# Performance work log

Measured on AMD Instinct MI355X. Metric: run time of the kernel, lower is better.

The kernel has to match this reference:

```python
"""Hybrid parallel-branch autoregressive decoder trunk (DEPTH layers + final RMSNorm).

Per layer l:
  x = x + 0.5 * SwiGLU_1(RMSNorm(x))                       (macaron half-step 1)
  h = RMSNorm(x); z = h @ W_in  (one combined projection, columns partitioned)
  yA = mLSTM matrix memory   (4 heads x 256, chunkwise-parallel, stabilised)
  yB = MoBA block-sparse attention (8 heads x 128, NoPE, top-3 past blocks + own block)
  yC = conv1d(4) + RG-LRU recurrence, times GeLU gate branch (8 channel blocks x 128)
  x = x + W_out( sum_b sigmoid(g_b) * (y_b @ W_up_b) )     (per-channel gates from z)
  x = x + 0.5 * SwiGLU_2(RMSNorm(x))                       (macaron half-step 2)
out = RMSNorm_final(x)
Input x: (BATCH, SEQ, D_MODEL) float32. Output: (BATCH, SEQ, D_MODEL).
"""
import jax
import jax.numpy as jnp
from jax import lax
import numpy as np

D_MODEL = 2048
BATCH = 1
SEQ = 8192
DEPTH = 4

MLSTM_WIDTH = D_MODEL // 2
MLSTM_HEADS = 4
MLSTM_HEAD_DIM = MLSTM_WIDTH // MLSTM_HEADS
MLSTM_CHUNK = 64
MOBA_WIDTH = D_MODEL // 2
MOBA_HEADS = 8
MOBA_BLOCK = 256
MOBA_TOPK = 3
MOBA_QCHUNK = 64
LRU_WIDTH = D_MODEL // 2
LRU_BLOCKS = 8
LRU_BLOCK_DIM = LRU_WIDTH // LRU_BLOCKS
LRU_CONV = 4
LRU_C = 8.0
D_FF = ((8 * D_MODEL // 3 + 127) // 128) * 128
EPS = 1e-6
IN_SPLITS = (MLSTM_WIDTH, MLSTM_WIDTH, MLSTM_WIDTH, MLSTM_WIDTH, MLSTM_HEADS, MLSTM_HEADS, MOBA_WIDTH, MOBA_WIDTH, MOBA_WIDTH, LRU_WIDTH, LRU_WIDTH, D_MODEL, D_MODEL, D_MODEL)
N_IN = sum(IN_SPLITS)


def rms_norm(x, g):
    xf = x.astype(jnp.float32)
    y = xf * lax.rsqrt(jnp.mean(xf * xf, axis=-1, keepdims=True) + EPS)
    return (y * g.astype(jnp.float32)).astype(x.dtype)


def swiglu(h, w_gate, w_up, w_down):
    return (jax.nn.silu(h @ w_gate) * (h @ w_up)) @ w_down


def to_heads(t, n_heads):
    b, s, w = t.shape
    return t.reshape(b, s, n_heads, w // n_heads).transpose(0, 2, 1, 3)


def from_heads(t):
    b, h, s, d = t.shape
    return t.transpose(0, 2, 1, 3).reshape(b, s, h * d)


def mlstm_chunkwise(q, k, v, i_pre, log_f):
    b, h, s, d = q.shape
    nc = s // MLSTM_CHUNK

    def to_chunks(t):
        return jnp.moveaxis(t.reshape(b, h, nc, MLSTM_CHUNK, *t.shape[3:]), 2, 0)

    causal = jnp.tril(jnp.ones((MLSTM_CHUNK, MLSTM_CHUNK), dtype=bool))

    def step(carry, inp):
        c_state, n_state, m_state = carry
        qc, kc, vc, ic, fc = inp
        bcum = jnp.cumsum(fc, axis=-1)
        d_intra = jnp.where(causal, bcum[..., :, None] - bcum[..., None, :] + ic[..., None, :], -jnp.inf)
        d_inter = bcum + m_state[..., None]
        m_t = jnp.maximum(jnp.max(d_intra, axis=-1), d_inter)
        w_intra = jnp.exp(d_intra - m_t[..., None])
        w_inter = jnp.exp(d_inter - m_t)
        sc = jnp.einsum('bhtd,bhsd->bhts', qc, kc) * w_intra
        num = jnp.einsum('bhts,bhsd->bhtd', sc, vc) + w_inter[..., None] * jnp.einsum('bhtk,bhvk->bhtv', qc, c_state)
        den = jnp.sum(sc, axis=-1) + w_inter * jnp.einsum('bhtk,bhk->bht', qc, n_state)
        h_out = num / jnp.maximum(jnp.abs(den), jnp.exp(-m_t))[..., None]
        b_last = bcum[..., -1]
        g = b_last[..., None] - bcum + ic
        m_new = jnp.maximum(b_last + m_state, jnp.max(g, axis=-1))
        decay = jnp.exp(b_last + m_state - m_new)
        w = jnp.exp(g - m_new[..., None])
        c_new = decay[..., None, None] * c_state + jnp.einsum('bhs,bhsv,bhsk->bhvk', w, vc, kc)
        n_new = decay[..., None] * n_state + jnp.einsum('bhs,bhsk->bhk', w, kc)
        return (c_new, n_new, m_new), h_out

    init = (jnp.zeros((b, h, d, d), jnp.float32), jnp.zeros((b, h, d), jnp.float32), jnp.zeros((b, h), jnp.float32))
    _, hs = lax.scan(step, init, (to_chunks(q), to_chunks(k), to_chunks(v), to_chunks(i_pre), to_chunks(log_f)))
    return jnp.moveaxis(hs, 0, 2).reshape(b, h, s, d)


def mlstm_branch(q, k, v, o_pre, i_pre, f_pre, b_i, b_f, head_gain):
    f32 = jnp.float32
    qh = to_heads(q.astype(f32), MLSTM_HEADS)
    kh = to_heads(k.astype(f32), MLSTM_HEADS) * (MLSTM_HEAD_DIM ** -0.5)
    vh = to_heads(v.astype(f32), MLSTM_HEADS)
    ig = (i_pre.astype(f32) + b_i.astype(f32)).transpose(0, 2, 1)
    lf = jax.nn.log_sigmoid(f_pre.astype(f32) + b_f.astype(f32)).transpose(0, 2, 1)
    hh = mlstm_chunkwise(qh, kh, vh, ig, lf)
    hh = hh * lax.rsqrt(jnp.mean(hh * hh, axis=-1, keepdims=True) + EPS)
    hh = from_heads(hh) * head_gain.astype(f32)
    return (jax.nn.sigmoid(o_pre.astype(f32)) * hh).astype(q.dtype)


def moba_attention(q, k, v):
    f32 = jnp.float32
    b, h, s, d = q.shape
    n_blk = -(-s // MOBA_BLOCK)
    s_pad = n_blk * MOBA_BLOCK
    pad = ((0, 0), (0, 0), (0, s_pad - s), (0, 0))
    q, k, v = jnp.pad(q, pad), jnp.pad(k, pad), jnp.pad(v, pad)
    kb = k.reshape(b, h, n_blk, MOBA_BLOCK, d)
    vb = v.reshape(b, h, n_blk, MOBA_BLOCK, d)
    k_mean = jnp.mean(kb.astype(f32), axis=3)
    q_blk = jnp.arange(s_pad) // MOBA_BLOCK
    past = jnp.arange(n_blk)[None, :] < q_blk[:, None]
    gate = jnp.einsum('bhtd,bhnd->bhtn', q.astype(f32), k_mean)
    gate = jnp.where(past, gate, -jnp.inf)
    top_k = min(MOBA_TOPK, n_blk)
    _, sel = lax.top_k(gate, top_k)
    sel_valid = sel < q_blk[None, None, :, None]
    scale = d ** -0.5
    bi = jnp.arange(b)[:, None, None, None]
    hi = jnp.arange(h)[None, :, None, None]

    def one_block(c):
        start = c * MOBA_QCHUNK
        qc = lax.dynamic_slice_in_dim(q, start, MOBA_QCHUNK, axis=2)
        sc = lax.dynamic_slice_in_dim(sel, start, MOBA_QCHUNK, axis=2)
        ok = lax.dynamic_slice_in_dim(sel_valid, start, MOBA_QCHUNK, axis=2)
        k_sel = kb[bi, hi, sc]
        v_sel = vb[bi, hi, sc]
        s_sel = jnp.einsum('bhqd,bhqnkd->bhqnk', qc, k_sel).astype(f32) * scale
        s_sel = jnp.where(ok[..., None], s_sel, -jnp.inf).reshape(b, h, MOBA_QCHUNK, top_k * MOBA_BLOCK)
        own = start // MOBA_BLOCK
        k_own = lax.dynamic_index_in_dim(kb, own, axis=2, keepdims=False)
        v_own = lax.dynamic_index_in_dim(vb, own, axis=2, keepdims=False)
        s_own = jnp.einsum('bhqd,bhkd->bhqk', qc, k_own).astype(f32) * scale
        q_pos = start + jnp.arange(MOBA_QCHUNK)
        k_pos = own * MOBA_BLOCK + jnp.arange(MOBA_BLOCK)
        s_own = jnp.where(k_pos[None, :] <= q_pos[:, None], s_own, -jnp.inf)
        p = jax.nn.softmax(jnp.concatenate([s_sel, s_own], axis=-1), axis=-1).astype(v.dtype)
        p_sel = p[..., :top_k * MOBA_BLOCK].reshape(b, h, MOBA_QCHUNK, top_k, MOBA_BLOCK)
        p_own = p[..., top_k * MOBA_BLOCK:]
        return jnp.einsum('bhqnk,bhqnkd->bhqd', p_sel, v_sel) + jnp.einsum('bhqk,bhkd->bhqd', p_own, v_own)

    out = lax.map(one_block, jnp.arange(s_pad // MOBA_QCHUNK))
    out = jnp.moveaxis(out, 0, 2).reshape(b, h, s_pad, d)
    return out[:, :, :s]


def moba_branch(q, k, v):
    return from_heads(moba_attention(to_heads(q, MOBA_HEADS), to_heads(k, MOBA_HEADS), to_heads(v, MOBA_HEADS)))


def linear_recurrence_combine(e1, e2):
    a1, b1 = e1
    a2, b2 = e2
    return a1 * a2, a2 * b1 + b2


def rglru_branch(xr, gate, conv_w, conv_b, w_a, b_a, w_x, b_x, lam):
    f32 = jnp.float32
    b, s, c = xr.shape
    xc = lax.conv_general_dilated(xr, conv_w[:, None, :], window_strides=(1,), padding=[(LRU_CONV - 1, 0)], dimension_numbers=('NWC', 'WIO', 'NWC'), feature_group_count=c) + conv_b

    def block_diag(t, w, bias):
        return jnp.einsum('bsnc,ncd->bsnd', t.reshape(b, s, LRU_BLOCKS, LRU_BLOCK_DIM), w).reshape(b, s, c) + bias

    r = jax.nn.sigmoid(block_diag(xc, w_a, b_a).astype(f32))
    i = jax.nn.sigmoid(block_diag(xc, w_x, b_x).astype(f32))
    log_a = -LRU_C * r * jax.nn.softplus(-lam.astype(f32))
    a = jnp.exp(log_a)
    u = jnp.sqrt(-jnp.expm1(2.0 * log_a)) * (i * xc.astype(f32))
    _, hseq = lax.associative_scan(linear_recurrence_combine, (a, u), axis=1)
    return (hseq * jax.nn.gelu(gate.astype(f32))).astype(xr.dtype)


def setup_inputs(seed: int = 0) -> dict:
    key = jax.random.key(seed)
    ks = iter(jax.random.split(key, 40))
    f32 = jnp.float32
    L = DEPTH

    def nrm(shape, fan_in):
        return jax.random.normal(next(ks), shape, f32) * (fan_in ** -0.5)

    def gain(shape):
        return 1.0 + 0.01 * jax.random.normal(next(ks), shape, f32)

    def small(shape, scale=0.01):
        return scale * jax.random.normal(next(ks), shape, f32)

    x = jax.random.normal(next(ks), (BATCH, SEQ, D_MODEL), f32)
    ffn1_norm = gain((L, D_MODEL))
    ffn1_w_gate = nrm((L, D_MODEL, D_FF), D_MODEL)
    ffn1_w_up = nrm((L, D_MODEL, D_FF), D_MODEL)
    ffn1_w_down = nrm((L, D_FF, D_MODEL), D_FF)
    mix_norm = gain((L, D_MODEL))
    w_in = nrm((L, D_MODEL, N_IN), D_MODEL)
    mlstm_b_i = small((L, MLSTM_HEADS), 0.1)
    mlstm_b_f = jnp.linspace(3.0, 6.0, MLSTM_HEADS, dtype=f32)[None, :] + small((L, MLSTM_HEADS), 0.1)
    mlstm_head_norm = gain((L, MLSTM_WIDTH))
    lru_conv_w = nrm((L, LRU_CONV, LRU_WIDTH), LRU_CONV)
    lru_conv_b = small((L, LRU_WIDTH))
    lru_w_a = nrm((L, LRU_BLOCKS, LRU_BLOCK_DIM, LRU_BLOCK_DIM), LRU_BLOCK_DIM)
    lru_b_a = small((L, LRU_WIDTH))
    lru_w_x = nrm((L, LRU_BLOCKS, LRU_BLOCK_DIM, LRU_BLOCK_DIM), LRU_BLOCK_DIM)
    lru_b_x = small((L, LRU_WIDTH))
    a0 = jax.random.uniform(next(ks), (L, LRU_WIDTH), f32, 0.9, 0.999)
    p0 = a0 ** (1.0 / LRU_C)
    lru_lambda = jnp.log(p0) - jnp.log1p(-p0)
    w_up_a = nrm((L, MLSTM_WIDTH, D_MODEL), MLSTM_WIDTH)
    w_up_b = nrm((L, MOBA_WIDTH, D_MODEL), MOBA_WIDTH)
    w_up_c = nrm((L, LRU_WIDTH, D_MODEL), LRU_WIDTH)
    w_out = nrm((L, D_MODEL, D_MODEL), D_MODEL)
    ffn2_norm = gain((L, D_MODEL))
    ffn2_w_gate = nrm((L, D_MODEL, D_FF), D_MODEL)
    ffn2_w_up = nrm((L, D_MODEL, D_FF), D_MODEL)
    ffn2_w_down = nrm((L, D_FF, D_MODEL), D_FF)
    final_norm = gain((D_MODEL,))
    return {'x': x, 'ffn1_norm': ffn1_norm, 'ffn1_w_gate': ffn1_w_gate, 'ffn1_w_up': ffn1_w_up, 'ffn1_w_down': ffn1_w_down,
            'mix_norm': mix_norm, 'w_in': w_in, 'mlstm_b_i': mlstm_b_i, 'mlstm_b_f': mlstm_b_f, 'mlstm_head_norm': mlstm_head_norm,
            'lru_conv_w': lru_conv_w, 'lru_conv_b': lru_conv_b, 'lru_w_a': lru_w_a, 'lru_b_a': lru_b_a, 'lru_w_x': lru_w_x,
            'lru_b_x': lru_b_x, 'lru_lambda': lru_lambda, 'w_up_a': w_up_a, 'w_up_b': w_up_b, 'w_up_c': w_up_c, 'w_out': w_out,
            'ffn2_norm': ffn2_norm, 'ffn2_w_gate': ffn2_w_gate, 'ffn2_w_up': ffn2_w_up, 'ffn2_w_down': ffn2_w_down,
            'final_norm': final_norm}


def reference(x, ffn1_norm, ffn1_w_gate, ffn1_w_up, ffn1_w_down, mix_norm, w_in, mlstm_b_i, mlstm_b_f, mlstm_head_norm,
              lru_conv_w, lru_conv_b, lru_w_a, lru_b_a, lru_w_x, lru_b_x, lru_lambda, w_up_a, w_up_b, w_up_c, w_out,
              ffn2_norm, ffn2_w_gate, ffn2_w_up, ffn2_w_down, final_norm):
    split_points = np.cumsum(np.array(IN_SPLITS))[:-1].tolist()
    for l in range(DEPTH):
        x = x + 0.5 * swiglu(rms_norm(x, ffn1_norm[l]), ffn1_w_gate[l], ffn1_w_up[l], ffn1_w_down[l])
        h = rms_norm(x, mix_norm[l])
        z = h @ w_in[l]
        (aq, ak, av, ao, ai, af, bq, bk, bv, cx, cg, ga, gb, gc) = jnp.split(z, split_points, axis=-1)
        y_a = mlstm_branch(aq, ak, av, ao, ai, af, mlstm_b_i[l], mlstm_b_f[l], mlstm_head_norm[l]) @ w_up_a[l]
        y_b = moba_branch(bq, bk, bv) @ w_up_b[l]
        y_c = rglru_branch(cx, cg, lru_conv_w[l], lru_conv_b[l], lru_w_a[l], lru_b_a[l], lru_w_x[l], lru_b_x[l], lru_lambda[l]) @ w_up_c[l]
        merged = jax.nn.sigmoid(ga) * y_a + jax.nn.sigmoid(gb) * y_b + jax.nn.sigmoid(gc) * y_c
        x = x + merged @ w_out[l]
        x = x + 0.5 * swiglu(rms_norm(x, ffn2_norm[l]), ffn2_w_gate[l], ffn2_w_up[l], ffn2_w_down[l])
    return rms_norm(x, final_norm)
```

## Files before the change

kernel.hip:

```cpp
#include <hip/hip_runtime.h>
#include <cstdio>
#include <cstdint>
#include <cstring>
#define LAS __attribute__((address_space(3)))
typedef unsigned short bf16;
constexpr int T_SEQ = 8192, DM = 2048, DFF = 5504, NLAYER = 4;
constexpr int NGU = 2 * DFF;
constexpr int NZ = 13312;
constexpr int NZP = 15616;
constexpr int NZT = 2048;
constexpr int Z_AQ = 0, Z_AK = 1024, Z_AO = 2048, Z_BQ = 3072, Z_BK = 4096, Z_CX = 5120, Z_CG = 6144, Z_GA = 7168, Z_GB = 9216, Z_GC = 11264;
constexpr int ZT_AV = 0, ZT_BV = 1024;
constexpr float RMS_EPS = 1e-6f;
__device__ __forceinline__ float bf2f(unsigned short b) { return __uint_as_float(((unsigned)b) << 16); }
__device__ __forceinline__ unsigned short f2bf(float f) { unsigned u = __float_as_uint(f); return (unsigned short)((u + 0x7fffu + ((u >> 16) & 1u)) >> 16); }
__device__ __forceinline__ float sigmoidf_(float x) { return 1.f / (1.f + __expf(-x)); }
__device__ __forceinline__ float lo_bf(unsigned w) { return __uint_as_float(w << 16); }
__device__ __forceinline__ float hi_bf(unsigned w) { return __uint_as_float(w & 0xffff0000u); }
__device__ __forceinline__ int win_src_col(int n) {
    if (n < 2048) return n;
    if (n < 3072) return 3072 + (n - 2048);
    if (n < 5120) return n + 1032;
    if (n < 13312) return n + 2056;
    if (n < 13320) return 4096 + (n - 13312);
    if (n < 13568) return -1;
    if (n < 14592) return 2048 + (n - 13568);
    return 6152 + (n - 14592);
}
#define MIX_LRU 1
#define MIX_ML 1
#define MIX_MOBA 1
namespace pg8 {
#define PG8_LAS __attribute__((address_space(3)))
typedef unsigned short bf16_t;
typedef short bf16x8 __attribute__((ext_vector_type(8)));
typedef float f32x4 __attribute__((ext_vector_type(4)));
typedef unsigned u32x4 __attribute__((ext_vector_type(4)));
constexpr int BM = 256, BK = 64, HALF = 128, HTB = HALF * BK * 2  , STAGE_BYTES = 8 * HTB, NXCD = 8, WGM = 8;

__host__ __device__ __forceinline__ int lds_byte(int r, int c) { const int st = (r >> 4) * 2 + (c >> 5), rr = r & 15, cc = c & 31, ob = rr * 64 + cc * 2; return st * 1024 + (ob ^ (((ob >> 9) & 1) << 5)); }
__host__ __device__ __forceinline__ void stage_rc(int b, int& R, int& C) { const int st = b / 1024, sb = b % 1024, swz = sb ^ (((sb >> 9) & 1) << 5); R = (st >> 1) * 16 + swz / 64; C = (st & 1) * 32 + (swz % 64) / 2; }
__host__ __device__ __forceinline__ int perm32(int rho) { const int n = rho >> 4, i = rho & 15; return 8 * (i >> 2) + 4 * n + (i & 3); }

struct Unit { int pm, pn, aux; };
struct Gemm { const bf16_t* A; const bf16_t* Bt; int M, N, K; };

struct StaticOrder {
    int nM, nN, nwg, G, c;
    __host__ __device__ void init(int M, int N, int G_, int c_) { nM = M / BM; nN = N / BM; nwg = nM * nN; G = G_; c = c_; }
    __host__ __device__ __forceinline__ bool next(int i, Unit& u) const {
        const long L = (long)i * G + c; if (L >= nwg) return false;
        int wgid = (int)L; { const int q = nwg / NXCD, r = nwg % NXCD, xcd = wgid % NXCD, off = wgid / NXCD; wgid = (xcd < r ? xcd * (q + 1) : r * (q + 1) + (xcd - r) * q) + off; }
        const int nig = WGM * nN, gid = wgid / nig, fm = gid * WGM, gsz = (nM - fm) < WGM ? (nM - fm) : WGM;
        u.pm = fm + ((wgid % nig) % gsz); u.pn = (wgid % nig) / gsz; u.aux = 0; return true;
    }
    __device__ __forceinline__ void bases(const Gemm& g, const Unit& u, size_t tstep, const char*& a, const char*& b) const { a = (const char*)g.A + (size_t)u.pm * tstep; b = (const char*)g.Bt + (size_t)u.pn * tstep; }
    __device__ __forceinline__ void a_ready(const Unit&) const {}
    __device__ __forceinline__ void done(const Unit&) const {}
};
__device__ __forceinline__ unsigned cvt_pk_bf16(float lo, float hi) { unsigned r; asm volatile("v_cvt_pk_bf16_f32 %0, %1, %2" : "=v"(r) : "v"(lo), "v"(hi)); return r; }
typedef float f32x2 __attribute__((ext_vector_type(2)));
typedef unsigned u32x2 __attribute__((ext_vector_type(2)));
__device__ __forceinline__ float fast_sigmoid(float x) { return __builtin_amdgcn_rcpf(1.f + __expf(-x)); }
__device__ __forceinline__ void row_rstd8(const PG8_LAS float* tab, int rloc, float (&rs)[2][4]) {
#pragma unroll
    for (int ai = 0; ai < 2; ++ai)
#pragma unroll
        for (int m = 0; m < 4; ++m) rs[ai][m] = tab[rloc + ai * HALF + m * 16];
}
__device__ __forceinline__ void rstd_table(const float* SSQ, PG8_LAS float* tab, int panel, int tid) {
    asm volatile("" : "+v"(tid));
    const float* p = SSQ + ((size_t)panel * BM + (tid >> 1)) * 32 + (tid & 1) * 16; float t = 0.f;
#pragma unroll
    for (int q = 0; q < 4; ++q) { const f32x4 a = *(const f32x4*)(p + 4 * q); t += (a[0] + a[1]) + (a[2] + a[3]); }
    t += __shfl_xor(t, 1);
    if ((tid & 1) == 0) tab[tid >> 1] = __builtin_amdgcn_rsqf(t * (1.f / 2048.f) + 1e-6f);
    asm volatile("s_waitcnt lgkmcnt(0)" ::: "memory"); __builtin_amdgcn_s_barrier(); asm volatile("" ::: "memory");
}
struct EpiSwiGLU {
    static constexpr bool PERM = true, AFTER_DRAIN = false;
    bf16_t* O; const float* SSQ; const PG8_LAS float* tab; int ldc; int panel;
    __device__ __forceinline__ void operator()(const f32x4 (&acc)[2][2][4][2], const Unit& u, int wr, int wc, int fr, int fq) const {
        const int row0 = u.pm * BM + wr * 64 + fr, col0 = u.pn * HALF + wc * 32 + 8 * fq;
        float rs[2][4]; row_rstd8(tab, wr * 64 + fr, rs);
#pragma unroll
        for (int ai = 0; ai < 2; ++ai)
#pragma unroll
            for (int m = 0; m < 4; ++m) { bf16_t* rowp = O + (size_t)(row0 + ai * HALF + m * 16) * ldc + col0;
                const f32x2 r2 = (f32x2){rs[ai][m], rs[ai][m]}; f32x2 h2[4];
#pragma unroll
                for (int n = 0; n < 2; ++n)
#pragma unroll
                    for (int q = 0; q < 2; ++q) { const f32x2 g = (f32x2){acc[ai][0][m][n][2 * q], acc[ai][0][m][n][2 * q + 1]} * r2, up = (f32x2){acc[ai][1][m][n][2 * q], acc[ai][1][m][n][2 * q + 1]} * r2;
                        const f32x2 t = g * (-1.4426950408889634f); f32x2 d; d.x = __builtin_amdgcn_exp2f(t.x); d.y = __builtin_amdgcn_exp2f(t.y); d = d + 1.0f;
                        f32x2 rc; rc.x = __builtin_amdgcn_rcpf(d.x); rc.y = __builtin_amdgcn_rcpf(d.y); h2[n * 2 + q] = (g * up) * rc; }
                u32x4 w; w.x = cvt_pk_bf16(h2[0].x, h2[0].y); w.y = cvt_pk_bf16(h2[1].x, h2[1].y); w.z = cvt_pk_bf16(h2[2].x, h2[2].y); w.w = cvt_pk_bf16(h2[3].x, h2[3].y);
                *(u32x4*)rowp = w; }
    }
};
struct EpiResAdd {
    static constexpr bool PERM = false, AFTER_DRAIN = false;
    float* X; bf16_t* XB; float* SSQ; int ldc; float alpha;
    __device__ __forceinline__ void operator()(const f32x4 (&acc)[2][2][4][2], const Unit& u, int wr, int wc, int fr, int fq) const {
        const int row0 = u.pm * BM + wr * 64 + fr, col0 = u.pn * BM + wc * 32 + 4 * fq;
        u32x2 xv[3][4];
#define RA_LOAD(rg, b) do { const bf16_t* rp_ = XB + (size_t)(row0 + ((rg) >> 2) * HALF + ((rg) & 3) * 16) * ldc + col0; \
            xv[b][0] = *(const u32x2*)(rp_); xv[b][1] = *(const u32x2*)(rp_ + 16); xv[b][2] = *(const u32x2*)(rp_ + HALF); xv[b][3] = *(const u32x2*)(rp_ + HALF + 16); } while (0)
        RA_LOAD(0, 0); RA_LOAD(1, 1);
#pragma unroll
        for (int rg = 0; rg < 8; ++rg) { const int ai = rg >> 2, m = rg & 3;
            if (rg + 2 < 8) RA_LOAD(rg + 2, (rg + 2) % 3);
            const size_t row = (size_t)(row0 + ai * HALF + m * 16); bf16_t* rowb = XB + row * ldc + col0; float ss = 0.f;
#pragma unroll
            for (int bj = 0; bj < 2; ++bj)
#pragma unroll
                for (int n = 0; n < 2; ++n) { const u32x2 o = xv[rg % 3][bj * 2 + n]; const f32x4 p = acc[ai][bj][m][n] * alpha;
                    u32x2 w; w.x = cvt_pk_bf16(__uint_as_float(o.x << 16) + p[0], __uint_as_float(o.x & 0xffff0000u) + p[1]); w.y = cvt_pk_bf16(__uint_as_float(o.y << 16) + p[2], __uint_as_float(o.y & 0xffff0000u) + p[3]);
                    *(u32x2*)(rowb + bj * HALF + n * 16) = w;
                    const float r0 = __uint_as_float(w.x << 16), r1 = __uint_as_float(w.x & 0xffff0000u), r2 = __uint_as_float(w.y << 16), r3 = __uint_as_float(w.y & 0xffff0000u);
                    ss += (r0 * r0 + r1 * r1) + (r2 * r2 + r3 * r3); }
            ss += __shfl_xor(ss, 16); ss += __shfl_xor(ss, 32);
            if (fq == 0) SSQ[row * 32 + u.pn * 4 + wc] = ss; }
#undef RA_LOAD
    }
};
struct EpiZ {
    static constexpr bool PERM = true, AFTER_DRAIN = false;
    bf16_t* Z; float* G; bf16_t* ZT; const float* SSQ; const PG8_LAS float* tab; int ldz; int ldt; int panel; int pad;
    __device__ __forceinline__ void operator()(const f32x4 (&acc)[2][2][4][2], const Unit& u, int wr, int wc, int fr, int fq) const {
        const int row0 = u.pm * BM + wr * 64 + fr;
        if (u.aux == 0) {
            float rs[2][4]; row_rstd8(tab, wr * 64 + fr, rs);
            const int col0 = u.pn * BM + wc * 64 + 8 * fq;
#pragma unroll
            for (int ai = 0; ai < 2; ++ai)
#pragma unroll
                for (int m = 0; m < 4; ++m) { bf16_t* rowp = Z + (size_t)(row0 + ai * HALF + m * 16) * ldz + col0; const float r = rs[ai][m];
#pragma unroll
                    for (int bj = 0; bj < 2; ++bj) { const f32x4 v0 = acc[ai][bj][m][0] * r, v1 = acc[ai][bj][m][1] * r;
                        u32x4 w; w.x = cvt_pk_bf16(v0[0], v0[1]); w.y = cvt_pk_bf16(v0[2], v0[3]); w.z = cvt_pk_bf16(v1[0], v1[1]); w.w = cvt_pk_bf16(v1[2], v1[3]);
                        *(u32x4*)(rowp + bj * 32) = w; } }
        } else if (u.aux == 1) {
            float rs[2][4]; row_rstd8(tab, wr * 64 + fr, rs);
            if (wc == 0 && fq == 0) {
#pragma unroll
                for (int ai = 0; ai < 2; ++ai)
#pragma unroll
                    for (int m = 0; m < 4; ++m) { float* gp = G + (size_t)(row0 + ai * HALF + m * 16) * 8;
                        *(f32x4*)gp = acc[ai][0][m][0] * rs[ai][m]; *(f32x4*)(gp + 4) = acc[ai][0][m][1] * rs[ai][m]; } }
        } else {
            const int tb = u.pn * BM + wc * 32 + 8 * fq; float rt[16];
#pragma unroll
            for (int j = 0; j < 16; ++j) rt[j] = tab[wc * 32 + 8 * fq + 128 * (j >> 3) + (j & 7)];
            const int col0 = tb;
#pragma unroll
            for (int ai = 0; ai < 2; ++ai)
#pragma unroll
                for (int m = 0; m < 4; ++m) { bf16_t* rowp = ZT + (size_t)(row0 + ai * HALF + m * 16) * ldt + col0;
#pragma unroll
                    for (int bj = 0; bj < 2; ++bj) { const f32x4 v0 = acc[ai][bj][m][0], v1 = acc[ai][bj][m][1];
                        u32x4 w; w.x = cvt_pk_bf16(v0[0] * rt[8 * bj], v0[1] * rt[8 * bj + 1]); w.y = cvt_pk_bf16(v0[2] * rt[8 * bj + 2], v0[3] * rt[8 * bj + 3]);
                        w.z = cvt_pk_bf16(v1[0] * rt[8 * bj + 4], v1[1] * rt[8 * bj + 5]); w.w = cvt_pk_bf16(v1[2] * rt[8 * bj + 6], v1[3] * rt[8 * bj + 7]);
                        *(u32x4*)(rowp + bj * HALF) = w; } }
        }
    }
};
struct ZOrder : StaticOrder {
    __device__ __forceinline__ bool next(int i, Unit& u) const {
        if (!StaticOrder::next(i, u)) return false;
        const int v = u.pn;
        if (v < 52) u.aux = 0; else if (v == 52) u.aux = 1; else { u.aux = 2; u.pn = u.pm; u.pm = v - 53; }
        return true;
    }
    __device__ __forceinline__ void bases(const Gemm& g, const Unit& u, size_t tstep, const char*& a, const char*& b) const {
        if (u.aux == 2) { a = (const char*)g.Bt + (size_t)(53 + u.pm) * tstep; b = (const char*)g.A + (size_t)u.pn * tstep; }
        else { a = (const char*)g.A + (size_t)u.pm * tstep; b = (const char*)g.Bt + (size_t)u.pn * tstep; }
    }
};
struct EpiMerge {
    static constexpr bool PERM = true, AFTER_DRAIN = false;
    bf16_t* MG; const bf16_t* Zg; int ldm; int ldz; int gstride; int pad;
    __device__ __forceinline__ void operator()(const f32x4 (&acc)[2][2][4][2], const Unit& u, int wr, int wc, int fr, int fq) const {
        const int row0 = u.pm * BM + wr * 64 + fr, col0 = u.pn * BM + wc * 32 + 8 * fq; const bool first = (u.aux == 0); const bf16_t* zg = Zg + (size_t)u.aux * gstride;
#pragma unroll
        for (int ai = 0; ai < 2; ++ai)
#pragma unroll
            for (int m = 0; m < 4; ++m) { const size_t r = (size_t)(row0 + ai * HALF + m * 16);
#pragma unroll
                for (int bj = 0; bj < 2; ++bj) { const int c = col0 + bj * HALF;
                    const u32x4 gz = *(const u32x4*)(zg + r * ldz + c);
                    u32x4 old = (u32x4){0u, 0u, 0u, 0u}; if (!first) old = *(const u32x4*)(MG + r * ldm + c);
                    float o[8];
#pragma unroll
                    for (int j = 0; j < 4; ++j) { const unsigned gw = gz[j], ow = old[j];
                        const float g0 = __uint_as_float(gw << 16), g1 = __uint_as_float(gw & 0xffff0000u), o0 = __uint_as_float(ow << 16), o1 = __uint_as_float(ow & 0xffff0000u);
                        const float a0 = acc[ai][bj][m][j >> 1][(j & 1) * 2], a1 = acc[ai][bj][m][j >> 1][(j & 1) * 2 + 1];
                        o[2 * j] = o0 + fast_sigmoid(g0) * a0; o[2 * j + 1] = o1 + fast_sigmoid(g1) * a1; }
                    u32x4 w; w.x = cvt_pk_bf16(o[0], o[1]); w.y = cvt_pk_bf16(o[2], o[3]); w.z = cvt_pk_bf16(o[4], o[5]); w.w = cvt_pk_bf16(o[6], o[7]);
                    *(u32x4*)(MG + r * ldm + c) = w; } }
    }
};
struct MergeOrder : StaticOrder {
    size_t astride, bstride;
    __device__ __forceinline__ bool next(int i, Unit& u) const { if (!StaticOrder::next(i / 3, u)) return false; u.aux = i % 3; return true; }
    __device__ __forceinline__ void bases(const Gemm& g, const Unit& u, size_t tstep, const char*& a, const char*& b) const {
        a = (const char*)(g.A + (size_t)u.aux * astride) + (size_t)u.pm * tstep; b = (const char*)(g.Bt + (size_t)u.aux * bstride) + (size_t)u.pn * tstep; }
};
template <class Epi, class Sched, bool ALIGN_EPI = false, bool SP2 = false>
__device__ __forceinline__ void gemm_phase(PG8_LAS unsigned char* lds, const Gemm g, const Sched& S, const Epi& E) {
    int tid_ = threadIdx.x; asm volatile("" : "+v"(tid_));
    const int tid = tid_, wid = __builtin_amdgcn_readfirstlane(tid >> 6), lane = tid & 63, wr = wid >> 2, wc = wid & 3, fr = lane & 15, fq = lane >> 4;
    const int K = g.K, nt = K / BK;
    unsigned voffA[2], voffB[2];
#pragma unroll
    for (int i = 0; i < 2; ++i) { int R, C; stage_rc(tid * 16 + i * 8192, R, C); const int Rb = Epi::PERM ? ((R & ~31) + perm32(R & 31)) : R;
        voffA[i] = (unsigned)(R * K + C) * 2u; voffB[i] = (unsigned)(Rb * K + C) * 2u; }
    const size_t kstep = (size_t)(BK * 2);
    const size_t hstep = (size_t)HALF * K * 2;
    const size_t tstep = 2 * hstep;
    const unsigned ldsw = (unsigned)wid * 1024u;
    const int aoff = lds_byte(wr * 64 + fr, fq * 8), boff = lds_byte(wc * 32 + fr, fq * 8);
#define PG8_SA(b, h) (((b) * 2 + (h)) * HTB)
#define PG8_SB(b, h) ((4 + (b) * 2 + (h)) * HTB)
#define PG8_STAGE(bufoff, gbase, voff) do { _Pragma("unroll") for (int _i = 0; _i < 2; ++_i) \
        __builtin_amdgcn_global_load_lds((const unsigned*)((const char*)(gbase) + (voff)[_i]), (PG8_LAS unsigned*)(lds + (bufoff) + ldsw + _i * 8192), 16, 0, 0); } while (0)
#define PG8_LDA(dst, b, h) do { _Pragma("unroll") for (int m = 0; m < 4; ++m) _Pragma("unroll") for (int k = 0; k < 2; ++k) dst[m][k] = *(const PG8_LAS bf16x8*)(lds + PG8_SA(b, h) + aoff + m * 2048 + k * 1024); } while (0)
#define PG8_LDB(dst, b, h) do { _Pragma("unroll") for (int n = 0; n < 2; ++n) _Pragma("unroll") for (int k = 0; k < 2; ++k) dst[n][k] = *(const PG8_LAS bf16x8*)(lds + PG8_SB(b, h) + boff + n * 2048 + k * 1024); } while (0)
#define PG8_MMA(ai, bj, At, Bt) do { __builtin_amdgcn_s_setprio(1); _Pragma("unroll") for (int m = 0; m < 4; ++m) _Pragma("unroll") for (int n = 0; n < 2; ++n) _Pragma("unroll") for (int k = 0; k < 2; ++k) \
        acc[ai][bj][m][n] = __builtin_amdgcn_mfma_f32_16x16x32_bf16(Bt[n][k], At[m][k], acc[ai][bj][m][n], 0, 0, 0); __builtin_amdgcn_s_setprio(0); } while (0)
#define PG8_WAIT_V(n) asm volatile("s_waitcnt vmcnt(" #n ")" ::: "memory")
#define PG8_WAIT_L(n) asm volatile("s_waitcnt lgkmcnt(" #n ")" ::: "memory")
#define PG8_BAR __builtin_amdgcn_s_barrier()
#define PG8_SCHED __builtin_amdgcn_sched_barrier(0)
    Unit cur, nxt; int ui = 0;
    if (!S.next(0, cur)) return;
    f32x4 acc[2][2][4][2];
#pragma unroll
    for (int a = 0; a < 2; ++a)
#pragma unroll
        for (int b = 0; b < 2; ++b)
#pragma unroll
            for (int m = 0; m < 4; ++m)
#pragma unroll
                for (int n = 0; n < 2; ++n) acc[a][b][m][n] = (f32x4){0.f, 0.f, 0.f, 0.f};
    bf16x8 At[4][2], B0[2][2], B1[2][2];
    const char* cA; const char* cB; S.bases(g, cur, tstep, cA, cB);
    S.a_ready(cur);
    if constexpr (SP2) {
        PG8_STAGE(PG8_SB(0, 0), cB, voffB); PG8_STAGE(PG8_SB(0, 1), cB + hstep, voffB); PG8_STAGE(PG8_SA(0, 0), cA, voffA); PG8_STAGE(PG8_SA(0, 1), cA + hstep, voffA);
        if (wr == 1) PG8_BAR;
        PG8_WAIT_V(2); PG8_BAR;
        PG8_STAGE(PG8_SB(1, 0), cB + kstep, voffB); PG8_STAGE(PG8_SA(1, 0), cA + kstep, voffA); PG8_STAGE(PG8_SB(1, 1), cB + hstep + kstep, voffB);
        PG8_WAIT_V(6); PG8_BAR;
    } else {
        PG8_STAGE(PG8_SB(0, 0), cB, voffB); PG8_STAGE(PG8_SA(0, 0), cA, voffA); PG8_STAGE(PG8_SB(0, 1), cB + hstep, voffB); PG8_STAGE(PG8_SA(0, 1), cA + hstep, voffA);
        if (wr == 1) PG8_BAR;
        PG8_WAIT_V(4); PG8_BAR;
        PG8_STAGE(PG8_SB(1, 0), cB + kstep, voffB); PG8_STAGE(PG8_SA(1, 0), cA + kstep, voffA); PG8_STAGE(PG8_SB(1, 1), cB + hstep + kstep, voffB);
        PG8_WAIT_V(6); PG8_BAR;
    }
    for (;;) {
        const bool has_next = S.next(ui + 1, nxt);
        const char* nA = cA; const char* nB = cB; if (has_next) S.bases(g, nxt, tstep, nA, nB);
        for (int t = 0; t < nt; t += 2) {
            const bool last = (t == nt - 2);
            const char* a1 = cA + (size_t)(t + 1) * kstep;
            const char* a2 = last ? nA : cA + (size_t)(t + 2) * kstep; const char* b2 = last ? nB : cB + (size_t)(t + 2) * kstep;
            const char* a3 = a2 + kstep; const char* b3 = b2 + kstep;
            if (last && has_next) S.a_ready(nxt);
            if constexpr (SP2) {
            PG8_LDB(B0, 0, 0); PG8_LDB(B1, 0, 1); PG8_SCHED; PG8_LDA(At, 0, 0); PG8_STAGE(PG8_SA(1, 1), a1 + hstep, voffA);
            PG8_WAIT_V(8); PG8_WAIT_L(0); PG8_BAR; PG8_MMA(0, 0, At, B0); PG8_MMA(0, 1, At, B1); PG8_BAR; PG8_SCHED;
            PG8_LDA(At, 0, 1); PG8_STAGE(PG8_SB(0, 0), b2, voffB); PG8_STAGE(PG8_SB(0, 1), b2 + hstep, voffB); PG8_STAGE(PG8_SA(0, 0), a2, voffA);
            PG8_WAIT_V(8); PG8_WAIT_L(0); PG8_BAR; PG8_MMA(1, 0, At, B0); PG8_MMA(1, 1, At, B1); PG8_BAR; PG8_SCHED;
            PG8_LDB(B0, 1, 0); PG8_LDB(B1, 1, 1); PG8_SCHED; PG8_LDA(At, 1, 0); PG8_STAGE(PG8_SA(0, 1), a2 + hstep, voffA);
            PG8_WAIT_V(8); PG8_WAIT_L(0); PG8_BAR; PG8_MMA(0, 0, At, B0); PG8_MMA(0, 1, At, B1); PG8_BAR; PG8_SCHED;
            PG8_LDA(At, 1, 1); PG8_STAGE(PG8_SB(1, 0), b3, voffB); PG8_STAGE(PG8_SB(1, 1), b3 + hstep, voffB); PG8_STAGE(PG8_SA(1, 0), a3, voffA);
            PG8_WAIT_V(8); PG8_WAIT_L(0); PG8_BAR; PG8_MMA(1, 0, At, B0); PG8_MMA(1, 1, At, B1); PG8_BAR; PG8_SCHED;
            } else {
            PG8_LDB(B0, 0, 0); PG8_SCHED; PG8_LDA(At, 0, 0); PG8_STAGE(PG8_SA(1, 1), a1 + hstep, voffA);
            PG8_WAIT_L(8); PG8_BAR; PG8_WAIT_L(0); PG8_MMA(0, 0, At, B0); PG8_BAR; PG8_SCHED;
            PG8_LDB(B1, 0, 1); PG8_STAGE(PG8_SB(0, 0), b2, voffB);
            PG8_BAR; PG8_WAIT_L(0); PG8_MMA(0, 1, At, B1); PG8_BAR;
            PG8_LDA(At, 0, 1); PG8_STAGE(PG8_SA(0, 0), a2, voffA);
            PG8_BAR; PG8_WAIT_L(0); PG8_MMA(1, 0, At, B0); PG8_BAR; PG8_SCHED;
            PG8_STAGE(PG8_SB(0, 1), b2 + hstep, voffB);
            PG8_WAIT_V(6); PG8_BAR; PG8_MMA(1, 1, At, B1); PG8_BAR;
            PG8_LDB(B0, 1, 0); PG8_SCHED; PG8_LDA(At, 1, 0); PG8_STAGE(PG8_SA(0, 1), a2 + hstep, voffA);
            PG8_WAIT_L(8); PG8_BAR; PG8_WAIT_L(0); PG8_MMA(0, 0, At, B0); PG8_BAR; PG8_SCHED;
            PG8_LDB(B1, 1, 1); PG8_STAGE(PG8_SB(1, 0), b3, voffB);
            PG8_BAR; PG8_WAIT_L(0); PG8_MMA(0, 1, At, B1); PG8_BAR;
            PG8_LDA(At, 1, 1); PG8_STAGE(PG8_SA(1, 0), a3, voffA);
            PG8_BAR; PG8_WAIT_L(0); PG8_MMA(1, 0, At, B0); PG8_BAR; PG8_SCHED;
            PG8_STAGE(PG8_SB(1, 1), b3 + hstep, voffB);
            PG8_WAIT_V(6); PG8_BAR; PG8_MMA(1, 1, At, B1); PG8_BAR;
            }
        }
        if constexpr (ALIGN_EPI) { if (wr == 0) PG8_BAR; }
        if constexpr (!Epi::AFTER_DRAIN) { E(acc, cur, wr, wc, fr, fq); S.done(cur); }
        if (!has_next) break;
#pragma unroll
        for (int a = 0; a < 2; ++a)
#pragma unroll
            for (int b = 0; b < 2; ++b)
#pragma unroll
                for (int m = 0; m < 4; ++m)
#pragma unroll
                    for (int n = 0; n < 2; ++n) acc[a][b][m][n] = (f32x4){0.f, 0.f, 0.f, 0.f};
        cur = nxt; cA = nA; cB = nB; ++ui;
        if constexpr (ALIGN_EPI) { if (wr == 1) PG8_BAR; }
    }
    PG8_WAIT_V(0);
    if constexpr (!ALIGN_EPI) { if (wr == 0) PG8_BAR; }
    PG8_BAR;
    if constexpr (Epi::AFTER_DRAIN) { E.fused(acc, cur, wr, wc, fr, fq, lds, wid, lane); S.done(cur); }
#undef PG8_SA
#undef PG8_SB
#undef PG8_STAGE
#undef PG8_LDA
#undef PG8_LDB
#undef PG8_MMA
#undef PG8_WAIT_V
#undef PG8_WAIT_L
#undef PG8_BAR
#undef PG8_SCHED
}
}
#define XB_TMO      128
#define XB_XCNT(j)  (256  + 64 * (j))
#define XB_XSUB(j)  (1280 + 64 * (j))
#define XB_XGEN(j)  (2304 + 64 * (j))
#define XB_TOP      3328
#define XB_TOPGEN   3392
#define XCD_BAR_WORDS 3456
#define XB_SPIN_CAP (1u << 18)

__device__ __forceinline__ unsigned xb_ld(unsigned* p)              { return __hip_atomic_load(p, __ATOMIC_RELAXED, __HIP_MEMORY_SCOPE_AGENT); }
__device__ __forceinline__ unsigned xb_add(unsigned* p, unsigned v) { return __hip_atomic_fetch_add(p, v, __ATOMIC_RELAXED, __HIP_MEMORY_SCOPE_AGENT); }
__device__ __forceinline__ unsigned xb_xcc_id() { return (unsigned)__builtin_amdgcn_s_getreg((3 << 11) | 20) & 0xFu; }
#define XB_SPIN(cond, bar) do { unsigned _sp = 0; while (cond) { __builtin_amdgcn_s_sleep(1); \
    if ((++_sp & 255u) == 0u) { if (xb_ld(&(bar)[XB_TMO])) break; if (_sp > XB_SPIN_CAP) { atomicAdd(&(bar)[XB_TMO], 1u); break; } } } } while (0)

struct XcdBarrier {
    unsigned* bar; unsigned x;
    volatile LAS unsigned* st;
};

__device__ __forceinline__ XcdBarrier xcd_barrier_post(unsigned* bar, volatile LAS unsigned* st) {
    XcdBarrier b; b.bar = bar; b.x = xb_xcc_id(); b.st = st;
    if (threadIdx.x == 0) (void)xb_add(&bar[XB_XCNT(b.x)], 1u);
    return b;
}
__device__ __forceinline__ void xcd_barrier_complete(unsigned* bar, unsigned x, unsigned& nloc, unsigned& nx) {
    const unsigned G = gridDim.x * gridDim.y * gridDim.z;
    unsigned sum, cnt, mine, sp = 0u;
    for (;;) {
        sum = 0u; cnt = 0u; mine = 0u;
#pragma unroll
        for (unsigned j = 0; j < 16; ++j) { const unsigned c = xb_ld(&bar[XB_XCNT(j)]); sum += c; cnt += (c > 0u) ? 1u : 0u; mine = (j == x) ? c : mine; }
        if (sum == G) break;
        __builtin_amdgcn_s_sleep(1);
        if ((++sp & 255u) == 0u) { if (xb_ld(&bar[XB_TMO])) break; if (sp > XB_SPIN_CAP) { atomicAdd(&bar[XB_TMO], 1u); break; } }
    }
    nloc = mine > 0u ? mine : 1u; nx = cnt > 0u ? cnt : 1u;
}

__device__ __forceinline__ void xcd_barrier(const XcdBarrier& b) {
    asm volatile("s_waitcnt vmcnt(0)" ::: "memory");
    __syncthreads();
    if (threadIdx.x == 0) {
        unsigned* bar = b.bar;
        __builtin_amdgcn_s_waitcnt(0);
        unsigned nloc = b.st[0], nx = b.st[1];
        if (nloc == 0u) { xcd_barrier_complete(bar, b.x, nloc, nx); b.st[0] = nloc; b.st[1] = nx; }
        const unsigned old = xb_add(&bar[XB_XSUB(b.x)], 1u);
        const unsigned gen = old / nloc;
        if (old + 1u == (gen + 1u) * nloc) {
            __builtin_amdgcn_fence(__ATOMIC_RELEASE, "agent");
            asm volatile("s_waitcnt vmcnt(0)" ::: "memory");
            const unsigned og = xb_add(&bar[XB_TOP], 1u);
            const unsigned tg = og / nx;
            if (og + 1u == (tg + 1u) * nx) xb_add(&bar[XB_TOPGEN], 1u);
            else XB_SPIN(xb_ld(&bar[XB_TOPGEN]) == tg, bar);
            __builtin_amdgcn_fence(__ATOMIC_ACQUIRE, "agent");
            xb_add(&bar[XB_XGEN(b.x)], 1u);
            asm volatile("s_waitcnt vmcnt(0)" ::: "memory");
        } else {
            XB_SPIN(xb_ld(&bar[XB_XGEN(b.x)]) == gen, bar);
            __builtin_amdgcn_fence(__ATOMIC_ACQUIRE, "agent");
            asm volatile("s_waitcnt vmcnt(0)" ::: "memory");
        }
    }
    __syncthreads();
}
constexpr size_t MiB = 1u << 20;
constexpr size_t SZ_WGU = (size_t)NGU * DM * 2, SZ_WD = (size_t)DM * DFF * 2, SZ_WIN = (size_t)NZP * DM * 2, SZ_WUP = (size_t)DM * 1024 * 2, SZ_WOUT = (size_t)DM * DM * 2, SZ_LRUW = (size_t)8 * 256 * 128 * 2;
constexpr size_t LW_GU1 = 0, LW_D1 = LW_GU1 + SZ_WGU, LW_IN = LW_D1 + SZ_WD, LW_UPA = LW_IN + SZ_WIN, LW_UPB = LW_UPA + SZ_WUP, LW_UPC = LW_UPB + SZ_WUP, LW_OUT = LW_UPC + SZ_WUP,
                 LW_GU2 = LW_OUT + SZ_WOUT, LW_D2 = LW_GU2 + SZ_WGU, LW_LRU = LW_D2 + SZ_WD, LW_END = LW_LRU + SZ_LRUW;
constexpr size_t LW_STRIDE = (LW_END + MiB - 1) / MiB * MiB;
constexpr size_t SZ_Y = (size_t)T_SEQ * 1024 * 2;
constexpr size_t WS_CTL = 0, CTL_BYTES = 2 * MiB, WS_W = CTL_BYTES, WS_X = WS_W + NLAYER * LW_STRIDE, WS_HN = WS_X + (size_t)T_SEQ * DM * 4, WS_HID = WS_HN + (size_t)T_SEQ * DM * 2,
                 WS_Z = WS_HID + (size_t)T_SEQ * DFF * 2, WS_ZT = WS_Z + (size_t)T_SEQ * NZ * 2, WS_G = WS_ZT + (size_t)NZT * T_SEQ * 2, WS_YA = WS_G + 1 * MiB, WS_YB = WS_YA + SZ_Y, WS_YC = WS_YB + SZ_Y,
                 WS_MG = WS_YC + SZ_Y, WS_SCR = WS_MG + (size_t)T_SEQ * DM * 2;
constexpr size_t SC_XC = 0, SC_LA = SC_XC + (size_t)T_SEQ * 1024 * 4, SC_LU = SC_LA + (size_t)T_SEQ * 1024 * 4, SC_MLA = SC_LU + (size_t)T_SEQ * 1024 * 4, SC_MLM = SC_MLA + 1 * MiB, SC_MLF = SC_MLM + 1 * MiB,
                 SC_KM = SC_MLF + 1 * MiB, SC_CARRY = SC_KM + 1 * MiB, SC_AKT = SC_CARRY + 1 * MiB, SC_LST = SC_AKT + (size_t)1024 * T_SEQ * 2, SC_CST = SC_LST + (size_t)64 * 4 * 65536 * 4, SC_NL = SC_CST + (size_t)64 * 4 * 65536 * 2,
                 SC_NST = SC_NL + 1 * MiB, SC_BG = SC_NST + 1 * MiB, SC_MST = SC_BG + 1 * MiB, SC_SEL = SC_MST + 1 * MiB, SC_PLSE = SC_SEL + 1 * MiB, SC_PO = SC_PLSE + 1 * MiB, SC_SSQ = SC_PO + (size_t)T_SEQ * 8 * 3 * 128 * 2, SC_END = SC_SSQ + 1 * MiB;
constexpr size_t WS_END = WS_SCR + SC_END;
constexpr int CW_BAR = 1024, MAX_LAUNCH = 96, CW_Q = 512;
constexpr int LDS_STAGE = 131072, LDS_MISC = LDS_STAGE, LDS_BYTES = 147456;

#include <hip/hip_runtime.h>
__device__ __forceinline__ unsigned pk_bf16(float lo, float hi) { unsigned r; asm volatile("v_cvt_pk_bf16_f32 %0, %1, %2" : "=v"(r) : "v"(lo), "v"(hi)); return r; }
struct PItem { int l, hf, p_lo, p_hi; };
constexpr int MAX_ITEMS = 48;
struct MegaArgs { const float* in[26]; float* out; unsigned char* ws; int n_items, do_pro, do_fin, li; PItem items[MAX_ITEMS]; };
__device__ __forceinline__ float wave_sum(float v) {
#pragma unroll
    for (int o = 1; o < 64; o <<= 1) v += __shfl_xor(v, o);
    return v;
}
constexpr int CT_GU = (NGU / 64) * (DM / 64), CT_D = (DM / 64) * (DFF / 64), CT_IN = (NZP / 64) * (DM / 64), CT_UP = (DM / 64) * (1024 / 64), CT_OUT = (DM / 64) * (DM / 64), CT_LRU = 8 * 4 * 2;
constexpr int CT_LAYER = 2 * CT_GU + 2 * CT_D + CT_IN + 3 * CT_UP + CT_OUT + CT_LRU;
typedef float f32x4w __attribute__((ext_vector_type(4)));
typedef unsigned u32x4w __attribute__((ext_vector_type(4)));
struct ConvTile { const float* sp; const float* gs; bf16* dp; int K, Nsrc; float sc, gm; };
template <class KA> __device__ __forceinline__ ConvTile conv_desc(KA a, int gidx, int lane) {
    const int l = gidx / CT_LAYER; int r = gidx - l * CT_LAYER; unsigned char* lw = a->ws + WS_W + (size_t)l * LW_STRIDE;
    const float* s0; const float* s1 = nullptr; const float* gs = nullptr; bf16* dst; int K, Nsrc, mode = 0, ntn;
    if (r < CT_GU) { gs = a->in[1] + (size_t)l * DM; s0 = a->in[2] + (size_t)l * DM * DFF; s1 = a->in[3] + (size_t)l * DM * DFF; dst = (bf16*)(lw + LW_GU1); K = DM; Nsrc = DFF; mode = 1; ntn = NGU / 64; }
    else if ((r -= CT_GU) < CT_D) { s0 = a->in[4] + (size_t)l * DFF * DM; dst = (bf16*)(lw + LW_D1); K = DFF; Nsrc = DM; ntn = DM / 64; }
    else if ((r -= CT_D) < CT_IN) { gs = a->in[5] + (size_t)l * DM; s0 = a->in[6] + (size_t)l * DM * 15368; dst = (bf16*)(lw + LW_IN); K = DM; Nsrc = 15368; mode = 2; ntn = NZP / 64; }
    else if ((r -= CT_IN) < CT_LRU) { const int blk = r >> 3; r &= 7; s0 = a->in[12] + ((size_t)l * 8 + blk) * 128 * 128; s1 = a->in[14] + ((size_t)l * 8 + blk) * 128 * 128; dst = (bf16*)(lw + LW_LRU) + (size_t)blk * 256 * 128; K = 128; Nsrc = 128; mode = 3; ntn = 4; }
    else if ((r -= CT_LRU) < 3 * CT_UP) { const int b = r / CT_UP; r -= b * CT_UP; s0 = (b == 0 ? a->in[17] : (b == 1 ? a->in[18] : a->in[19])) + (size_t)l * 1024 * DM; dst = (bf16*)(lw + LW_UPA + (size_t)b * SZ_WUP); K = 1024; Nsrc = DM; ntn = DM / 64; }
    else if ((r -= 3 * CT_UP) < CT_OUT) { s0 = a->in[20] + (size_t)l * DM * DM; dst = (bf16*)(lw + LW_OUT); K = DM; Nsrc = DM; ntn = DM / 64; }
    else if ((r -= CT_OUT) < CT_GU) { gs = a->in[21] + (size_t)l * DM; s0 = a->in[22] + (size_t)l * DM * DFF; s1 = a->in[23] + (size_t)l * DM * DFF; dst = (bf16*)(lw + LW_GU2); K = DM; Nsrc = DFF; mode = 1; ntn = NGU / 64; }
    else { r -= CT_GU; s0 = a->in[24] + (size_t)l * DFF * DM; dst = (bf16*)(lw + LW_D2); K = DFF; Nsrc = DM; ntn = DM / 64; }
    int nti, kti; if (mode == 1 || mode == 2) { const int grp = r >> 7, w = r & 127; kti = w >> 2; nti = grp * 4 + (w & 3); } else { nti = r % ntn; kti = r / ntn; }
    const int n0 = nti * 64, k0 = kti * 64, n = n0 + (lane & 15) * 4; const float* src = s0; int col = n; float sc = 1.f;
    if (mode == 1) { const int b = (n >> 7) & 1; col = ((n >> 8) << 7) | (n & 127); src = b ? s1 : s0; }
    else if (mode == 2) { int nl = n; if (n < NZ) { const int p_ = n & 255; nl = (n & ~255) + 64 * ((p_ >> 5) & 3) + 32 * (p_ >> 7) + (p_ & 31); }
        col = win_src_col(nl); if (nl >= Z_AK && nl < Z_AO) sc = 0.0625f; }
    else if (mode == 3) { src = (n & 128) ? s1 : s0; col = n & 127; }
    if (col < 0) { sc = 0.f; col = 0; }
    ConvTile t; t.sp = src + (size_t)(k0 + (lane >> 4)) * Nsrc + col; t.gs = (gs ? gs : a->in[1]) + k0 % DM + (lane >> 4); t.gm = gs ? 1.f : 0.f; t.dp = dst + (size_t)n0 * K + k0; t.K = K; t.Nsrc = Nsrc; t.sc = sc; return t;
}
__device__ __forceinline__ void conv_load(const ConvTile& t, f32x4w (&v)[16], float (&g)[16]) {
#pragma unroll
    for (int i = 0; i < 16; ++i) g[i] = t.gs[4 * i];
#pragma unroll
    for (int i = 0; i < 16; ++i) g[i] = (g[i] * t.gm + (1.f - t.gm)) * t.sc;
#pragma unroll
    for (int i = 0; i < 16; ++i) v[i] = __builtin_nontemporal_load((const f32x4w*)(t.sp + (size_t)(4 * i) * t.Nsrc));
}
__device__ __forceinline__ void conv_finish(const ConvTile& t, const f32x4w (&v)[16], const float (&gg)[16], LAS unsigned short* tl, int lane) {
    const int nl = (lane & 15) * 4;
#pragma unroll
    for (int i = 0; i < 16; ++i) { const float g = gg[i];
        LAS unsigned* w = (LAS unsigned*)(tl + (4 * i + (lane >> 4)) * 66 + nl); w[0] = pk_bf16(v[i][0] * g, v[i][1] * g); w[1] = pk_bf16(v[i][2] * g, v[i][3] * g); }
    asm volatile("s_waitcnt lgkmcnt(0)" ::: "memory");
    const int kc = (lane & 7) * 8;
#pragma unroll
    for (int q = 0; q < 8; ++q) { const int r = 8 * q + (lane >> 3); unsigned w[4];
#pragma unroll
        for (int e = 0; e < 4; ++e) w[e] = (unsigned)tl[(kc + 2 * e) * 66 + r] | ((unsigned)tl[(kc + 2 * e + 1) * 66 + r] << 16);
        __builtin_nontemporal_store((u32x4w){w[0], w[1], w[2], w[3]}, (u32x4w*)(t.dp + (size_t)r * t.K + kc)); }
    asm volatile("s_waitcnt lgkmcnt(0)" ::: "memory");
}
template <class KA> __device__ __forceinline__ void convert_range(KA a, LAS unsigned char* lds, int t_lo, int t_hi, int rank, int nrank) {
    int tid_ = threadIdx.x; asm volatile("" : "+v"(tid_));
    const int lane = tid_ & 63, wave = __builtin_amdgcn_readfirstlane(tid_ >> 6); LAS unsigned short* tl = (LAS unsigned short*)(lds + wave * 16384);
    const int stride = nrank * 8; int it = t_lo + rank * 8 + wave;
    if (it >= t_hi) return;
    f32x4w va[16], vb[16]; float ga[16], gb[16];
    ConvTile ta = conv_desc(a, it, lane), tb = ta; conv_load(ta, va, ga);
    for (;;) {
        const bool nb = (it + stride) < t_hi; if (nb) { tb = conv_desc(a, it + stride, lane); conv_load(tb, vb, gb); }
        conv_finish(ta, va, ga, tl, lane);
        if (!nb) break;
        const bool na = (it + 2 * stride) < t_hi; if (na) { ta = conv_desc(a, it + 2 * stride, lane); conv_load(ta, va, ga); }
        conv_finish(tb, vb, gb, tl, lane);
        if (!na) break;
        it += 2 * stride;
    }
}
constexpr int CVT_PRO = 8704, CVT_GU = 9600, CVT_Z = 7400, CVT_TOTAL = NLAYER * CT_LAYER;
__host__ __device__ constexpr int cvt_slot_lo(int q) { return CVT_PRO + (q / 3) * (2 * CVT_GU + CVT_Z) + (q % 3 == 0 ? 0 : (q % 3 == 1 ? CVT_GU : CVT_GU + CVT_Z)); }
__host__ __device__ constexpr int cvt_slot_hi(int q) { return cvt_slot_lo(q) + (q % 3 == 1 ? CVT_Z : CVT_GU); }
__host__ __device__ constexpr int cvt_need_before(int q) {
    return (q / 3) * CT_LAYER + (q % 3 == 0 ? CT_GU + CT_D + CT_IN : (q % 3 == 1 ? CT_GU + CT_D + CT_IN + CT_LRU + 3 * CT_UP + CT_OUT + CT_GU : CT_LAYER + ((q / 3) + 1 < NLAYER ? CT_GU : 0))); }
__host__ __device__ constexpr bool cvt_schedule_ok() { if (CVT_PRO < CT_GU) return false; for (int q = 0; q < 3 * NLAYER; ++q) { const int hi = cvt_slot_hi(q) < CVT_TOTAL ? cvt_slot_hi(q) : CVT_TOTAL; if (hi < cvt_need_before(q)) return false; } return cvt_slot_hi(3 * NLAYER - 1) >= CVT_TOTAL; }
static_assert(cvt_schedule_ok(), "conversion schedule: a weight matrix would be read before it is converted");
__device__ __forceinline__ void phase_xinit(const float* x, float* X, bf16* XB, float* SSQ) {
    int tid_ = threadIdx.x; asm volatile("" : "+v"(tid_));
    const int lane = tid_ & 63, gw = blockIdx.x * 8 + (tid_ >> 6), nw = gridDim.x * 8;
    for (int row = gw; row < T_SEQ; row += nw) {
        const float4* xr = (const float4*)(x + (size_t)row * DM) + lane;
        float4 v[8]; float ss = 0.f;
#pragma unroll
        for (int j = 0; j < 8; ++j) v[j] = xr[64 * j];
#pragma unroll
        for (int j = 0; j < 8; ++j) { const unsigned w0 = pk_bf16(v[j].x, v[j].y), w1 = pk_bf16(v[j].z, v[j].w); ((uint2*)(XB + (size_t)row * DM))[lane + 64 * j] = make_uint2(w0, w1);
            const float r0 = lo_bf(w0), r1 = hi_bf(w0), r2 = lo_bf(w1), r3 = hi_bf(w1); ss += (r0 * r0 + r1 * r1) + (r2 * r2 + r3 * r3); }
        ss = wave_sum(ss);
        if (lane < 32) SSQ[(size_t)row * 32 + lane] = (lane == 0) ? ss : 0.f;
    }
}
__device__ __forceinline__ void phase_final(const bf16* XB, const float* g, float* out) {
    int tid_ = threadIdx.x; asm volatile("" : "+v"(tid_));
    const int lane = tid_ & 63, gw = blockIdx.x * 8 + (tid_ >> 6), nw = gridDim.x * 8;
    for (int row = gw; row < T_SEQ; row += nw) {
        const uint4* xr = (const uint4*)(XB + (size_t)row * DM) + lane;
        uint4 w[4]; float ss = 0.f;
#pragma unroll
        for (int j = 0; j < 4; ++j) w[j] = xr[64 * j];
#pragma unroll
        for (int j = 0; j < 4; ++j) { const float a0 = lo_bf(w[j].x), a1 = hi_bf(w[j].x), a2 = lo_bf(w[j].y), a3 = hi_bf(w[j].y), a4 = lo_bf(w[j].z), a5 = hi_bf(w[j].z), a6 = lo_bf(w[j].w), a7 = hi_bf(w[j].w);
            ss += (a0 * a0 + a1 * a1) + (a2 * a2 + a3 * a3) + (a4 * a4 + a5 * a5) + (a6 * a6 + a7 * a7); }
        const float rstd = rsqrtf(wave_sum(ss) * (1.f / DM) + RMS_EPS);
#pragma unroll
        for (int j = 0; j < 4; ++j) { const float4 g0 = *(const float4*)(g + 512 * j + 8 * lane), g1 = *(const float4*)(g + 512 * j + 8 * lane + 4); float* o = out + (size_t)row * DM + 512 * j + 8 * lane;
            *(float4*)o = make_float4(lo_bf(w[j].x) * rstd * g0.x, hi_bf(w[j].x) * rstd * g0.y, lo_bf(w[j].y) * rstd * g0.z, hi_bf(w[j].y) * rstd * g0.w);
            *(float4*)(o + 4) = make_float4(lo_bf(w[j].z) * rstd * g1.x, hi_bf(w[j].z) * rstd * g1.y, lo_bf(w[j].w) * rstd * g1.z, hi_bf(w[j].w) * rstd * g1.w); }
    }
}
__device__ __forceinline__ void phase_norm(const float* src, const float* g, bf16* obf, float* of32, float* xcopy) {
    int tid_ = threadIdx.x; asm volatile("" : "+v"(tid_));
    const int lane = tid_ & 63, gw = blockIdx.x * 8 + (tid_ >> 6), nw = gridDim.x * 8;
    const float4* gr = (const float4*)g + lane;
    for (int row = gw; row < T_SEQ; row += nw) {
        const float4* xr = (const float4*)(src + (size_t)row * DM) + lane;
        float4 v[8]; float ss = 0.f;
#pragma unroll
        for (int j = 0; j < 8; ++j) { v[j] = xr[64 * j]; ss += v[j].x * v[j].x + v[j].y * v[j].y + v[j].z * v[j].z + v[j].w * v[j].w; }
        const float rstd = rsqrtf(wave_sum(ss) * (1.f / DM) + RMS_EPS);
        if (xcopy) {
#pragma unroll
            for (int j = 0; j < 8; ++j) ((float4*)(xcopy + (size_t)row * DM))[lane + 64 * j] = v[j]; }
#pragma unroll
        for (int j = 0; j < 8; ++j) { const float4 gg = gr[64 * j]; const float a = v[j].x * rstd * gg.x, b = v[j].y * rstd * gg.y, c = v[j].z * rstd * gg.z, d = v[j].w * rstd * gg.w;
            if (of32) ((float4*)(of32 + (size_t)row * DM))[lane + 64 * j] = make_float4(a, b, c, d);
            else ((uint2*)(obf + (size_t)row * DM))[lane + 64 * j] = make_uint2((unsigned)f2bf(a) | ((unsigned)f2bf(b) << 16), (unsigned)f2bf(c) | ((unsigned)f2bf(d) << 16)); }
    }
}
typedef short bf16x8 __attribute__((ext_vector_type(8)));
typedef short bf16x4 __attribute__((ext_vector_type(4)));
typedef float f32x16 __attribute__((ext_vector_type(16)));
typedef float f32x4v __attribute__((ext_vector_type(4)));
typedef unsigned u32x4v __attribute__((ext_vector_type(4)));
#define MFMA32(a, b, c) __builtin_amdgcn_mfma_f32_32x32x16_bf16((a), (b), (c), 0, 0, 0)
__device__ __forceinline__ bf16x8 pack8(const float* v) { typedef unsigned u32x4_ __attribute__((ext_vector_type(4))); u32x4_ w; w.x = pk_bf16(v[0], v[1]); w.y = pk_bf16(v[2], v[3]); w.z = pk_bf16(v[4], v[5]); w.w = pk_bf16(v[6], v[7]); return __builtin_bit_cast(bf16x8, w); }
__device__ __forceinline__ float gelu_tanh_f(float x) { const float u = 0.7978845608028654f * (x + 0.044715f * x * x * x); const float th = 1.f - 2.f / (1.f + __expf(2.f * u)); return 0.5f * x * (1.f + th); }
__device__ __forceinline__ int kperm(int r) { return (r & 0x13) | ((r & 4) << 1) | ((r & 8) >> 1); }
__device__ __forceinline__ float neg_expm1_small(float x, float a_half) {
    const float p = -x * (1.f + x * (0.5f + x * (0.16666667f + x * (0.041666668f + x * (0.0083333338f + x * 0.0013888889f)))));
    return (x > -0.25f) ? p : (1.f - a_half * a_half);
}
#define LRU_BAR() do { asm volatile("s_waitcnt vmcnt(0) lgkmcnt(0)" ::: "memory"); __builtin_amdgcn_s_barrier(); asm volatile("" ::: "memory"); } while (0)
template <int PASS> __device__ __forceinline__ void lru_pass(const bf16* Z, const bf16* LW, const float* cw_g, const float* cb_g, const float* b_a, const float* b_x, const float* lam,
                                                              float2* CARRY, bf16* YC, LAS unsigned char* lds) {
    int tid_ = threadIdx.x; asm volatile("" : "+v"(tid_));
    const int tid = tid_, lane = tid & 63, wave = __builtin_amdgcn_readfirstlane(tid >> 6), r = lane & 31, hh = lane >> 5, jt = wave & 3, th = wave >> 2;
    LAS unsigned short* RAW = (LAS unsigned short*)lds; LAS unsigned char* XC = lds + 36864; LAS unsigned short* GT = (LAS unsigned short*)(lds + 69632);
    LAS float* xcomp = (LAS float*)(lds + LDS_MISC + 1024);
    for (int u = blockIdx.x; u < 512; u += gridDim.x) {
        const int R = u >> 3, blk = u & 7, tok0 = R * 128, dd = 32 * jt + r, d = blk * 128 + dd;
        LRU_BAR();
        { int t_ = tid; asm volatile("" : "+v"(t_));
#pragma unroll
          for (int i = 0; i < 5; ++i) { const int idx = t_ + 512 * i; if (idx < 131 * 16) { const int row = idx >> 4, c = idx & 15, t = tok0 - 3 + row; u32x4v v = (u32x4v){0u, 0u, 0u, 0u};
              if (t >= 0) v = *(const u32x4v*)(Z + (size_t)t * NZ + Z_CX + blk * 128 + c * 8); *(LAS u32x4v*)(RAW + row * 128 + c * 8) = v; } }
          if (PASS == 2) {
#pragma unroll
              for (int i = 0; i < 4; ++i) { const int idx = t_ + 512 * i, row = idx >> 4, c = idx & 15; *(LAS u32x4v*)(GT + row * 128 + c * 8) = *(const u32x4v*)(Z + (size_t)(tok0 + row) * NZ + Z_CG + blk * 128 + c * 8); } } }
        const bf16* wt = LW + (size_t)blk * 256 * 128;
        bf16x8 ba[8], bx[8];
#pragma unroll
        for (int s = 0; s < 8; ++s) { ba[s] = *(const bf16x8*)(wt + (size_t)dd * 128 + 16 * s + 8 * hh); bx[s] = *(const bf16x8*)(wt + (size_t)(128 + dd) * 128 + 16 * s + 8 * hh); }
        const float bav = b_a[d], bxv = b_x[d], sp8 = 8.f * log1pf(expf(-lam[d]));
        const float w0 = cw_g[d], w1 = cw_g[1024 + d], w2 = cw_g[2048 + d], w3 = cw_g[3072 + d], wb = cb_g[d];
        float hc = 0.f;
        if (PASS == 2) { for (int q0 = 0; q0 < R; q0 += 8) { float2 cc[8];
#pragma unroll
                for (int j = 0; j < 8; ++j) cc[j] = (q0 + j < R) ? CARRY[(size_t)(q0 + j) * 1024 + d] : make_float2(1.f, 0.f);
#pragma unroll
                for (int j = 0; j < 8; ++j) hc = hc * cc[j].x + cc[j].y; } }
        LRU_BAR();
        { const int c8 = tid & 15; const float* cwp = cw_g + blk * 128 + c8 * 8; float cw[4][8], cbv[8];
#pragma unroll
          for (int jj = 0; jj < 4; ++jj) { const float4 q0 = *(const float4*)(cwp + jj * 1024), q1 = *(const float4*)(cwp + jj * 1024 + 4); cw[jj][0] = q0.x; cw[jj][1] = q0.y; cw[jj][2] = q0.z; cw[jj][3] = q0.w; cw[jj][4] = q1.x; cw[jj][5] = q1.y; cw[jj][6] = q1.z; cw[jj][7] = q1.w; }
          { const float4 q0 = *(const float4*)(cb_g + blk * 128 + c8 * 8), q1 = *(const float4*)(cb_g + blk * 128 + c8 * 8 + 4); cbv[0] = q0.x; cbv[1] = q0.y; cbv[2] = q0.z; cbv[3] = q0.w; cbv[4] = q1.x; cbv[5] = q1.y; cbv[6] = q1.z; cbv[7] = q1.w; }
#pragma unroll
          for (int i = 0; i < 4; ++i) { const int t = (tid >> 4) + 32 * i; float xv[8];
#pragma unroll
              for (int e = 0; e < 8; ++e) xv[e] = cbv[e];
#pragma unroll
              for (int jj = 0; jj < 4; ++jj) { const u32x4v raw = *(const LAS u32x4v*)(RAW + (t + jj) * 128 + c8 * 8);
                  xv[0] += cw[jj][0] * lo_bf(raw[0]); xv[1] += cw[jj][1] * hi_bf(raw[0]); xv[2] += cw[jj][2] * lo_bf(raw[1]); xv[3] += cw[jj][3] * hi_bf(raw[1]);
                  xv[4] += cw[jj][4] * lo_bf(raw[2]); xv[5] += cw[jj][5] * hi_bf(raw[2]); xv[6] += cw[jj][6] * lo_bf(raw[3]); xv[7] += cw[jj][7] * hi_bf(raw[3]); }
              *(LAS bf16x8*)(XC + t * 256 + ((c8 ^ (t & 15)) << 4)) = pack8(xv); } }
        LRU_BAR();
        float av[2][16], uv[2][16]; float Aw = 1.f, Hw = 0.f;
        float Ag[2][4], Hg[2][4], Ap[2][4], Hp[2][4];
#pragma unroll
        for (int tt = 0; tt < 2; ++tt) {
            const int tl0 = 64 * th + 32 * tt;
            f32x16 accA, accX;
#pragma unroll
            for (int i = 0; i < 16; ++i) { accA[i] = 0.f; accX[i] = 0.f; }
#pragma unroll
            for (int s = 0; s < 8; ++s) { const bf16x8 af = *(const LAS bf16x8*)(XC + (tl0 + r) * 256 + (((2 * s + hh) ^ (r & 15)) << 4)); accA = MFMA32(af, ba[s], accA); accX = MFMA32(af, bx[s], accX); }
#pragma unroll
            for (int gq = 0; gq < 4; ++gq) { const int t0 = tl0 + 8 * gq + 4 * hh; float cxr[7];
#pragma unroll
                for (int q = 0; q < 7; ++q) cxr[q] = bf2f(RAW[(t0 + q) * 128 + dd]);
#pragma unroll
                for (int e = 0; e < 4; ++e) { const int i = 4 * gq + e;
                    const float xc = wb + w0 * cxr[e] + w1 * cxr[e + 1] + w2 * cxr[e + 2] + w3 * cxr[e + 3];
                    const float rr = __builtin_amdgcn_rcpf(1.f + __expf(-(accA[i] + bav))), ig = __builtin_amdgcn_rcpf(1.f + __expf(-(accX[i] + bxv)));
                    const float la = -sp8 * rr, a_ = __expf(la); av[tt][i] = a_; uv[tt][i] = __builtin_amdgcn_sqrtf(neg_expm1_small(2.f * la, a_)) * (ig * xc); } }
#pragma unroll
            for (int gq = 0; gq < 4; ++gq) { float A = av[tt][4 * gq], H = uv[tt][4 * gq];
#pragma unroll
                for (int e = 1; e < 4; ++e) { H = H * av[tt][4 * gq + e] + uv[tt][4 * gq + e]; A *= av[tt][4 * gq + e]; }
                Ag[tt][gq] = A; Hg[tt][gq] = H; Ap[tt][gq] = __shfl_xor(A, 32); Hp[tt][gq] = __shfl_xor(H, 32); }
#pragma unroll
            for (int p = 0; p < 8; ++p) { const bool own = ((p & 1) == hh); const float A = own ? Ag[tt][p >> 1] : Ap[tt][p >> 1], H = own ? Hg[tt][p >> 1] : Hp[tt][p >> 1]; Hw = Hw * A + H; Aw *= A; }
        }
        if (hh == 0) { xcomp[(wave * 32 + r) * 2] = Aw; xcomp[(wave * 32 + r) * 2 + 1] = Hw; }
        LRU_BAR();
        if (PASS == 1) {
            if (th == 0 && hh == 0) { const float A1 = xcomp[((wave + 4) * 32 + r) * 2], H1 = xcomp[((wave + 4) * 32 + r) * 2 + 1]; CARRY[(size_t)R * 1024 + d] = make_float2(Aw * A1, Hw * A1 + H1); }
        } else {
            if (th == 1) { const float A0 = xcomp[((wave - 4) * 32 + r) * 2], H0 = xcomp[((wave - 4) * 32 + r) * 2 + 1]; hc = hc * A0 + H0; }
#pragma unroll
            for (int tt = 0; tt < 2; ++tt) { const int tl0 = 64 * th + 32 * tt; float hin[4];
#pragma unroll
                for (int p = 0; p < 8; ++p) { const bool own = ((p & 1) == hh); if (own) hin[p >> 1] = hc; const float A = own ? Ag[tt][p >> 1] : Ap[tt][p >> 1], H = own ? Hg[tt][p >> 1] : Hp[tt][p >> 1]; hc = hc * A + H; }
#pragma unroll
                for (int gq = 0; gq < 4; ++gq) { float h = hin[gq]; const int t0 = tl0 + 8 * gq + 4 * hh;
#pragma unroll
                    for (int e = 0; e < 4; ++e) { h = h * av[tt][4 * gq + e] + uv[tt][4 * gq + e];
                        YC[(size_t)(tok0 + t0 + e) * 1024 + d] = f2bf(h * gelu_tanh_f(bf2f(GT[(t0 + e) * 128 + dd]))); } } }
        }
    }
    LRU_BAR();
}
__device__ __forceinline__ float wave_incl_sum(float v, int lane) {
#pragma unroll
    for (int o = 1; o < 64; o <<= 1) { const float t = __shfl_up(v, o); if (lane >= o) v += t; }
    return v;
}
__device__ __forceinline__ float wave_incl_max(float v, int lane) {
#pragma unroll
    for (int o = 1; o < 64; o <<= 1) { const float t = __shfl_up(v, o); if (lane >= o) v = fmaxf(v, t); }
    return v;
}
__device__ __forceinline__ float wave_max(float v) {
#pragma unroll
    for (int o = 1; o < 64; o <<= 1) v = fmaxf(v, __shfl_xor(v, o));
    return v;
}
constexpr int ML_L = 128, ML_NC = T_SEQ / ML_L;
struct ChunkGates { float a0, a1, b0, b1, Bc; };
__device__ __forceinline__ ChunkGates chunk_gates(const float* G, float bi, float bfv, int tok0, int h, int lane) {
    const size_t t = (size_t)tok0 + 2 * lane;
    const float ip0 = G[t * 8 + h] + bi, fp0 = G[t * 8 + 4 + h] + bfv, ip1 = G[(t + 1) * 8 + h] + bi, fp1 = G[(t + 1) * 8 + 4 + h] + bfv;
    const float lf0 = fminf(fp0, 0.f) - log1pf(expf(-fabsf(fp0))), lf1 = fminf(fp1, 0.f) - log1pf(expf(-fabsf(fp1)));
    const float s1 = lf0 + lf1, inc = wave_incl_sum(s1, lane), excl = inc - s1;
    ChunkGates g; g.b0 = excl + lf0; g.b1 = inc; g.Bc = __builtin_bit_cast(float, __builtin_amdgcn_readlane(__builtin_bit_cast(int, inc), 63)); g.a0 = ip0 - g.b0; g.a1 = ip1 - g.b1; return g;
}
__device__ __forceinline__ void ml_ktrans(const bf16* Z, bf16* AKT, LAS unsigned char* lds) {
    int tid_ = threadIdx.x; asm volatile("" : "+v"(tid_));
    const int lane = tid_ & 63, wave = __builtin_amdgcn_readfirstlane(tid_ >> 6), gw = blockIdx.x * 8 + wave, nw = gridDim.x * 8;
    LAS unsigned short* tl = (LAS unsigned short*)(lds + wave * 16384);
    for (int u = gw; u < 2048; u += nw) { const int tok0 = (u >> 4) * 64, ch0 = (u & 15) * 64;
#pragma unroll
        for (int i = 0; i < 8; ++i) { const int tk = 8 * i + (lane >> 3), cc = (lane & 7) * 8;
            *(LAS u32x4v*)(tl + tk * 72 + cc) = *(const u32x4v*)(Z + (size_t)(tok0 + tk) * NZ + Z_AK + ch0 + cc); }
        asm volatile("s_waitcnt lgkmcnt(0)" ::: "memory");
#pragma unroll
        for (int i = 0; i < 8; ++i) { const int ch = 8 * i + (lane >> 3), tc = (lane & 7) * 8; unsigned w[4];
#pragma unroll
            for (int e = 0; e < 4; ++e) w[e] = (unsigned)tl[(tc + 2 * e) * 72 + ch] | ((unsigned)tl[(tc + 2 * e + 1) * 72 + ch] << 16);
            *(uint4*)(AKT + (size_t)(ch0 + ch) * T_SEQ + tok0 + tc) = make_uint4(w[0], w[1], w[2], w[3]); }
        asm volatile("s_waitcnt lgkmcnt(0)" ::: "memory");
    }
}
template <int CHUNKS> __device__ __forceinline__ void ml_stage(LAS unsigned char* dst, const bf16* src, size_t row_stride, int tid) {
    asm volatile("" : "+v"(tid));
    u32x4v v[8];
#pragma unroll
    for (int i = 0; i < 8; ++i) { const int idx = tid + 512 * i, row = idx / CHUNKS, c = idx % CHUNKS; v[i] = *(const u32x4v*)(src + (size_t)row * row_stride + c * 8); }
#pragma unroll
    for (int i = 0; i < 8; ++i) { const int idx = tid + 512 * i, row = idx / CHUNKS, c = idx % CHUNKS; *(LAS u32x4v*)(dst + row * (CHUNKS * 16) + ((c ^ (row & 15)) << 4)) = v[i]; }
}
#define ML_BAR() do { asm volatile("s_waitcnt vmcnt(0) lgkmcnt(0)" ::: "memory"); __builtin_amdgcn_s_barrier(); asm volatile("" ::: "memory"); } while (0)
__device__ __forceinline__ void ml_local(const bf16* ZT, const bf16* AKT, const float* G, const float* b_i, const float* b_f, float* __restrict__ LST, float* __restrict__ NL, float2* __restrict__ BG, LAS unsigned char* lds) {
    int tid_ = threadIdx.x; asm volatile("" : "+v"(tid_));
    const int tid = tid_, lane = tid & 63, wave = __builtin_amdgcn_readfirstlane(tid >> 6), r = lane & 31, hh = lane >> 5, it = wave;
    LAS float* wl = (LAS float*)(lds + LDS_MISC + 12288);
    for (int u = blockIdx.x; u < ML_NC * 4; u += gridDim.x) { const int c = u >> 2, h = u & 3, tok0 = c * ML_L;
        ML_BAR();
        ml_stage<16>(lds, ZT + (size_t)(ZT_AV + h * 256) * T_SEQ + tok0, T_SEQ, tid);
        ml_stage<16>(lds + 65536, AKT + (size_t)(h * 256) * T_SEQ + tok0, T_SEQ, tid);
        if (wave == 0) { const ChunkGates cg = chunk_gates(G, b_i[h], b_f[h], tok0, h, lane);
            const float g0 = cg.Bc + cg.a0, g1 = cg.Bc + cg.a1, Gc = wave_max(fmaxf(g0, g1));
            wl[2 * lane] = __expf(g0 - Gc); wl[2 * lane + 1] = __expf(g1 - Gc);
            if (lane == 0) BG[h * ML_NC + c] = make_float2(cg.Bc, Gc); }
        ML_BAR();
        f32x16 acc[8];
#pragma unroll
        for (int jt = 0; jt < 8; ++jt)
#pragma unroll
            for (int i = 0; i < 16; ++i) acc[jt][i] = 0.f;
        const int vrow = 32 * it + r, x = r & 15;
#pragma unroll 2
        for (int s = 0; s < 8; ++s) {
            const u32x4v vr = *(const LAS u32x4v*)(lds + vrow * 256 + (((2 * s + hh) ^ x) << 4));
            const f32x4v w0 = *(const LAS f32x4v*)(wl + 16 * s + 8 * hh), w1 = *(const LAS f32x4v*)(wl + 16 * s + 8 * hh + 4);
            float vv[8] = {lo_bf(vr[0]) * w0[0], hi_bf(vr[0]) * w0[1], lo_bf(vr[1]) * w0[2], hi_bf(vr[1]) * w0[3], lo_bf(vr[2]) * w1[0], hi_bf(vr[2]) * w1[1], lo_bf(vr[3]) * w1[2], hi_bf(vr[3]) * w1[3]};
            const bf16x8 af = pack8(vv);
#pragma unroll
            for (int jt = 0; jt < 8; ++jt) { const bf16x8 bfr = *(const LAS bf16x8*)(lds + 65536 + (32 * jt + r) * 256 + (((2 * s + hh) ^ x) << 4)); acc[jt] = MFMA32(af, bfr, acc[jt]); }
        }
        float* lo = LST + ((size_t)(c * 4 + h) * 256 + 32 * it + 4 * hh) * 256 + r;
#pragma unroll
        for (int jt = 0; jt < 8; ++jt)
#pragma unroll
            for (int i = 0; i < 16; ++i) lo[(size_t)((i & 3) + 8 * (i >> 2)) * 256 + 32 * jt] = acc[jt][i];
        { float ns = 0.f;
#pragma unroll
            for (int q = 0; q < 8; ++q) { const u32x4v kv = *(const LAS u32x4v*)(lds + 65536 + vrow * 256 + (((8 * hh + q) ^ x) << 4)); const f32x4v w0 = *(const LAS f32x4v*)(wl + 64 * hh + 8 * q), w1 = *(const LAS f32x4v*)(wl + 64 * hh + 8 * q + 4);
                ns += lo_bf(kv[0]) * w0[0] + hi_bf(kv[0]) * w0[1] + lo_bf(kv[1]) * w0[2] + hi_bf(kv[1]) * w0[3] + lo_bf(kv[2]) * w1[0] + hi_bf(kv[2]) * w1[1] + lo_bf(kv[3]) * w1[2] + hi_bf(kv[3]) * w1[3]; }
            ns += __shfl_xor(ns, 32);
            if (hh == 0) NL[(size_t)(c * 4 + h) * 256 + 32 * it + r] = ns; }
    }
    ML_BAR();
}
__device__ __forceinline__ void ml_scan(const float* __restrict__ LST, const float* __restrict__ NL, const float2* __restrict__ BG, bf16* __restrict__ CST, float* __restrict__ NST, float* __restrict__ MST) {
    int tid_ = threadIdx.x; asm volatile("" : "+v"(tid_));
    const int lane = tid_ & 63, wave = __builtin_amdgcn_readfirstlane(tid_ >> 6), gw = blockIdx.x * 8 + wave, nw = gridDim.x * 8;
    for (int u = gw; u < 2048; u += nw) {
        const int h = u >> 9; const size_t e = ((size_t)u * 64 + lane) * 2;
        const size_t eh = e - (size_t)h * 65536;
        float c0 = 0.f, c1 = 0.f, m = 0.f;
        const bool do_n = (u & 511) < 4;  const int nk = (u & 511) * 64 + lane;
        float nv = 0.f;
        for (int cb = 0; cb < ML_NC; cb += 8) {
            float2 lv[8], bg[8]; float nl[8];
#pragma unroll
            for (int j = 0; j < 8; ++j) { lv[j] = *(const float2*)(LST + (size_t)((cb + j) * 4 + h) * 65536 + eh); bg[j] = BG[h * ML_NC + cb + j]; nl[j] = do_n ? NL[(size_t)((cb + j) * 4 + h) * 256 + nk] : 0.f; }
#pragma unroll
            for (int j = 0; j < 8; ++j) { const int c = cb + j;
                *(unsigned*)(CST + (size_t)(c * 4 + h) * 65536 + eh) = pk_bf16(c0, c1);
                if (eh == 0) MST[h * ML_NC + c] = m;
                const float mn = fmaxf(bg[j].x + m, bg[j].y), dec = __expf(bg[j].x + m - mn), inj = __expf(bg[j].y - mn);
                c0 = dec * c0 + inj * lv[j].x; c1 = dec * c1 + inj * lv[j].y;
                if (do_n) { NST[(size_t)(c * 4 + h) * 256 + nk] = nv; nv = dec * nv + inj * nl[j]; }
                m = mn; }
        }
    }
}
__device__ __forceinline__ void ml_out(const bf16* Z, const bf16* ZT, const float* G, const float* b_i, const float* b_f, const bf16* CST, const float* NST, const float* MST, const float* gain, bf16* YA, LAS unsigned char* lds) {
    int tid_ = threadIdx.x; asm volatile("" : "+v"(tid_));
    const int tid = tid_, lane = tid & 63, wave = __builtin_amdgcn_readfirstlane(tid >> 6), r = lane & 31, hh = lane >> 5, qt = wave >> 1, dvh = wave & 1;
    LAS float* al = (LAS float*)(lds + LDS_MISC + 12288);
    LAS float* xch = (LAS float*)(lds + LDS_MISC + 1024);
    LAS unsigned char* TA = lds; LAS unsigned char* TB = lds + 65536;
    const int x = r & 15, kr = kperm(r), kx = kr & 15;
    for (int u = blockIdx.x; u < ML_NC * 4; u += gridDim.x) { const int c = u >> 2, h = u & 3, tok0 = c * ML_L;
        ML_BAR();
        ml_stage<32>(TA, Z + (size_t)tok0 * NZ + Z_AQ + h * 256, NZ, tid);
        ml_stage<16>(TB, CST + (size_t)(c * 4 + h) * 65536, 256, tid);
        if (wave == 0) { const ChunkGates cg = chunk_gates(G, b_i[h], b_f[h], tok0, h, lane);
            const float pm1 = fmaxf(cg.a0, cg.a1), inc = wave_incl_max(pm1, lane); float ex = __shfl_up(inc, 1); if (lane == 0) ex = -INFINITY;
            al[2 * lane] = cg.a0; al[2 * lane + 1] = cg.a1; al[128 + 2 * lane] = fmaxf(ex, cg.a0); al[128 + 2 * lane + 1] = inc; al[256 + 2 * lane] = cg.b0; al[256 + 2 * lane + 1] = cg.b1; }
        ML_BAR();
        const float mc = MST[h * ML_NC + c];
        const int tq = 32 * qt + r; const size_t tglob = (size_t)tok0 + tq;
        const float Mt = fmaxf(mc, al[128 + tq]), wi = __expf(mc - Mt), emt = __expf(-(al[256 + tq] + Mt));
        f32x16 acc[4];
#pragma unroll
        for (int dt = 0; dt < 4; ++dt)
#pragma unroll
            for (int i = 0; i < 16; ++i) acc[dt][i] = 0.f;
        const float* nrow = NST + (size_t)(c * 4 + h) * 256 + 8 * hh;
        float qn = 0.f;
#pragma unroll
        for (int half = 0; half < 2; ++half) {
            if (half == 1) { ML_BAR(); ml_stage<16>(TB, CST + (size_t)(c * 4 + h) * 65536 + 128, 256, tid); ML_BAR(); }
#pragma unroll 2
            for (int s8 = 0; s8 < 8; ++s8) { const int s = 8 * half + s8;
                const u32x4v qr = *(const LAS u32x4v*)(TA + tq * 512 + (((2 * s + hh) ^ x) << 4)); const bf16x8 qf = __builtin_bit_cast(bf16x8, qr);
                const float4 n0 = *(const float4*)(nrow + 16 * s), n1 = *(const float4*)(nrow + 16 * s + 4);
                qn += lo_bf(qr[0]) * n0.x + hi_bf(qr[0]) * n0.y + lo_bf(qr[1]) * n0.z + hi_bf(qr[1]) * n0.w + lo_bf(qr[2]) * n1.x + hi_bf(qr[2]) * n1.y + lo_bf(qr[3]) * n1.z + hi_bf(qr[3]) * n1.w;
#pragma unroll
                for (int dt = 0; dt < 4; ++dt) { const bf16x8 cf = *(const LAS bf16x8*)(TB + (128 * dvh + 32 * dt + r) * 256 + (((2 * s8 + hh) ^ x) << 4)); acc[dt] = MFMA32(cf, qf, acc[dt]); }
            }
        }
        qn += __shfl_xor(qn, 32);
#pragma unroll
        for (int dt = 0; dt < 4; ++dt)
#pragma unroll
            for (int i = 0; i < 16; ++i) acc[dt][i] *= wi;
        ML_BAR(); ml_stage<32>(TB, Z + (size_t)tok0 * NZ + Z_AK + h * 256, NZ, tid); ML_BAR();
        bf16x8 pf[4][2]; float dsum = 0.f;
#pragma unroll
        for (int kt = 0; kt < 4; ++kt) { if (kt <= qt) {
            f32x16 X;
#pragma unroll
            for (int i = 0; i < 16; ++i) X[i] = 0.f;
#pragma unroll 2
            for (int s = 0; s < 16; ++s) { const bf16x8 kf = *(const LAS bf16x8*)(TB + (32 * kt + kr) * 512 + (((2 * s + hh) ^ kx) << 4)), qf = *(const LAS bf16x8*)(TA + tq * 512 + (((2 * s + hh) ^ x) << 4)); X = MFMA32(kf, qf, X); }
            float P[16];
#pragma unroll
            for (int g8 = 0; g8 < 2; ++g8) { const int s0 = 32 * kt + 16 * g8 + 8 * hh; const f32x4v a0 = *(const LAS f32x4v*)(al + s0), a1 = *(const LAS f32x4v*)(al + s0 + 4);
#pragma unroll
                for (int e = 0; e < 8; ++e) { const float av = (e < 4) ? a0[e & 3] : a1[e & 3]; const float p = (s0 + e <= tq) ? X[8 * g8 + e] * __expf(av - Mt) : 0.f; P[8 * g8 + e] = p; dsum += p; } }
            pf[kt][0] = pack8(P); pf[kt][1] = pack8(P + 8); } }
        dsum += __shfl_xor(dsum, 32);
        ML_BAR(); ml_stage<16>(TB, ZT + (size_t)(ZT_AV + h * 256) * T_SEQ + tok0, T_SEQ, tid); ML_BAR();
#pragma unroll
        for (int kt = 0; kt < 4; ++kt) { if (kt <= qt) {
#pragma unroll
            for (int s2 = 0; s2 < 2; ++s2)
#pragma unroll
                for (int dt = 0; dt < 4; ++dt) { const bf16x8 vf = *(const LAS bf16x8*)(TB + (128 * dvh + 32 * dt + r) * 256 + (((4 * kt + 2 * s2 + hh) ^ x) << 4)); acc[dt] = MFMA32(vf, pf[kt][s2], acc[dt]); } } }
        const float den = dsum + wi * qn, inv = 1.f / fmaxf(fabsf(den), emt);
        float ss = 0.f;
#pragma unroll
        for (int dt = 0; dt < 4; ++dt)
#pragma unroll
            for (int i = 0; i < 16; ++i) { acc[dt][i] *= inv; ss += acc[dt][i] * acc[dt][i]; }
        ss += __shfl_xor(ss, 32);
        if (hh == 0) xch[wave * 32 + r] = ss;
        ML_BAR();
        const float rs = rsqrtf((ss + xch[(wave ^ 1) * 32 + r]) * (1.f / 256.f) + RMS_EPS);
#pragma unroll
        for (int dt = 0; dt < 4; ++dt)
#pragma unroll
            for (int gq = 0; gq < 4; ++gq) { const int dv0 = 128 * dvh + 32 * dt + 8 * gq + 4 * hh;
                const uint2 ow = *(const uint2*)(Z + tglob * NZ + Z_AO + h * 256 + dv0); const float4 gg = *(const float4*)(gain + h * 256 + dv0);
                const float y0 = sigmoidf_(lo_bf(ow.x)) * acc[dt][4 * gq] * rs * gg.x, y1 = sigmoidf_(hi_bf(ow.x)) * acc[dt][4 * gq + 1] * rs * gg.y,
                            y2 = sigmoidf_(lo_bf(ow.y)) * acc[dt][4 * gq + 2] * rs * gg.z, y3 = sigmoidf_(hi_bf(ow.y)) * acc[dt][4 * gq + 3] * rs * gg.w;
                *(uint2*)(YA + tglob * 1024 + h * 256 + dv0) = make_uint2(pk_bf16(y0, y1), pk_bf16(y2, y3)); }
    }
    ML_BAR();
}
constexpr float MOBA_SCALE = 0.08838834764831845f;
__device__ __forceinline__ void moba_kmean(const bf16* Z, float* KMP) {
    int tid_ = threadIdx.x; asm volatile("" : "+v"(tid_));
    const int lane = tid_ & 63, wave = __builtin_amdgcn_readfirstlane(tid_ >> 6), gw = blockIdx.x * 8 + wave, nw = gridDim.x * 8;
    for (int u = gw; u < 512; u += nw) { const int h = u >> 6, n = (u >> 1) & 31, half = u & 1; float s[8];
#pragma unroll
        for (int e = 0; e < 8; ++e) s[e] = 0.f;
        const bf16* kp = Z + (size_t)(n * 256 + half * 128 + (lane >> 4)) * NZ + Z_BK + h * 128 + (lane & 15) * 8;
#pragma unroll 8
        for (int j = 0; j < 32; ++j) { const uint4 w = *(const uint4*)(kp + (size_t)(4 * j) * NZ);
            s[0] += lo_bf(w.x); s[1] += hi_bf(w.x); s[2] += lo_bf(w.y); s[3] += hi_bf(w.y); s[4] += lo_bf(w.z); s[5] += hi_bf(w.z); s[6] += lo_bf(w.w); s[7] += hi_bf(w.w); }
#pragma unroll
        for (int e = 0; e < 8; ++e) { s[e] += __shfl_xor(s[e], 16); s[e] += __shfl_xor(s[e], 32); }
        if (lane < 16) { float* o = KMP + (size_t)u * 128 + lane * 8; *(float4*)o = make_float4(s[0], s[1], s[2], s[3]); *(float4*)(o + 4) = make_float4(s[4], s[5], s[6], s[7]); } }
}
__device__ __forceinline__ void top3_insert(float g, int n, float& v1, float& v2, float& v3, int& i1, int& i2, int& i3) {
    const bool b1 = (g > v1) || (g == v1 && n < i1), b2 = (g > v2) || (g == v2 && n < i2), b3 = (g > v3) || (g == v3 && n < i3);
    const float nv3 = b2 ? v2 : (b3 ? g : v3), nv2 = b1 ? v1 : (b2 ? g : v2), nv1 = b1 ? g : v1;
    const int ni3 = b2 ? i2 : (b3 ? n : i3), ni2 = b1 ? i1 : (b2 ? n : i2), ni1 = b1 ? n : i1;
    v1 = nv1; v2 = nv2; v3 = nv3; i1 = ni1; i2 = ni2; i3 = ni3;
}
__device__ __forceinline__ void moba_select(const bf16* Z, const float* KM, unsigned* SEL, float* PLSE, LAS unsigned char* lds) {
    int tid_ = threadIdx.x; asm volatile("" : "+v"(tid_));
    const int lane = tid_ & 63, wave = __builtin_amdgcn_readfirstlane(tid_ >> 6), r = lane & 31, hh = lane >> 5, gw = blockIdx.x * 8 + wave, nw = gridDim.x * 8;
    for (int u = gw; u < 2048; u += nw) { const int h = u & 7, t0 = (u >> 3) * 32, qb = t0 >> 8; const size_t t = (size_t)t0 + r;
        f32x16 X;
#pragma unroll
        for (int i = 0; i < 16; ++i) X[i] = 0.f;
        if (qb > 0) {
            const bf16* qp = Z + t * NZ + Z_BQ + h * 128 + 8 * hh;
            const float* kq = KM + ((size_t)(h * 32 + r) * 2) * 128 + 8 * hh;
#pragma unroll 2
            for (int s = 0; s < 8; ++s) { const bf16x8 qf = *(const bf16x8*)(qp + 16 * s);
                const float4 a0 = *(const float4*)(kq + 16 * s), a1 = *(const float4*)(kq + 16 * s + 4), b0 = *(const float4*)(kq + 128 + 16 * s), b1 = *(const float4*)(kq + 128 + 16 * s + 4);
                float km[8] = {(a0.x + b0.x) * (1.f / 256.f), (a0.y + b0.y) * (1.f / 256.f), (a0.z + b0.z) * (1.f / 256.f), (a0.w + b0.w) * (1.f / 256.f), (a1.x + b1.x) * (1.f / 256.f), (a1.y + b1.y) * (1.f / 256.f), (a1.z + b1.z) * (1.f / 256.f), (a1.w + b1.w) * (1.f / 256.f)};
                float hi[8], lo[8];
#pragma unroll
                for (int e = 0; e < 8; ++e) { hi[e] = __uint_as_float(__float_as_uint(km[e]) & 0xffff0000u); lo[e] = km[e] - hi[e]; }
                X = MFMA32(pack8(hi), qf, X); X = MFMA32(pack8(lo), qf, X); }
        }
        float v1 = -INFINITY, v2 = -INFINITY, v3 = -INFINITY; int i1 = 255, i2 = 255, i3 = 255;
#pragma unroll
        for (int i = 0; i < 16; ++i) { const int n = (i & 3) + 8 * (i >> 2) + 4 * hh; top3_insert((n < qb) ? X[i] : -INFINITY, (n < qb) ? n : 255, v1, v2, v3, i1, i2, i3); }
        const float p1 = __shfl_xor(v1, 32), p2 = __shfl_xor(v2, 32), p3 = __shfl_xor(v3, 32); const int j1 = __shfl_xor(i1, 32), j2 = __shfl_xor(i2, 32), j3 = __shfl_xor(i3, 32);
        top3_insert(p1, j1, v1, v2, v3, i1, i2, i3); top3_insert(p2, j2, v1, v2, v3, i1, i2, i3); top3_insert(p3, j3, v1, v2, v3, i1, i2, i3);
        if (hh == 0) { SEL[(size_t)h * T_SEQ + t] = (unsigned)i1 | ((unsigned)i2 << 8) | ((unsigned)i3 << 16);
            float* pl = PLSE + (t * 8 + h) * 3;
            if (i1 == 255) pl[0] = -INFINITY;
            if (i2 == 255) pl[1] = -INFINITY;
            if (i3 == 255) pl[2] = -INFINITY; }
    }
}
__device__ __forceinline__ void moba_stage(const bf16* Z, const bf16* ZT, int h, int kb, LAS unsigned char* lds, int tid) {
    asm volatile("" : "+v"(tid));
    u32x4v kv[8], vv[8];
#pragma unroll
    for (int i = 0; i < 8; ++i) { const int idx = tid + 512 * i, row = idx >> 4, c = idx & 15; kv[i] = *(const u32x4v*)(Z + (size_t)(kb * 256 + row) * NZ + Z_BK + h * 128 + c * 8); }
#pragma unroll
    for (int i = 0; i < 8; ++i) { const int idx = tid + 512 * i, row = idx >> 5, c = idx & 31; vv[i] = *(const u32x4v*)(ZT + (size_t)(ZT_BV + h * 128 + row) * T_SEQ + kb * 256 + c * 8); }
#pragma unroll
    for (int i = 0; i < 8; ++i) { const int idx = tid + 512 * i, row = idx >> 4, c = idx & 15; *(LAS u32x4v*)(lds + row * 256 + ((c ^ (row & 15)) << 4)) = kv[i]; }
#pragma unroll
    for (int i = 0; i < 8; ++i) { const int idx = tid + 512 * i, row = idx >> 5, c = idx & 31; *(LAS u32x4v*)(lds + 65536 + row * 512 + ((c ^ (row & 15)) << 4)) = vv[i]; }
}
__device__ __forceinline__ void moba_tile(const bf16* Z, LAS unsigned char* lds, int h, int nkt, int diag, size_t tq, int qloc, int r, int hh, f32x16 (&acc)[4], float& m_out, float& l_out) {
    bf16x8 qf[8];
    const bf16* qp = Z + tq * NZ + Z_BQ + h * 128 + 8 * hh;
#pragma unroll
    for (int s = 0; s < 8; ++s) qf[s] = *(const bf16x8*)(qp + 16 * s);
#pragma unroll
    for (int dt = 0; dt < 4; ++dt)
#pragma unroll
        for (int i = 0; i < 16; ++i) acc[dt][i] = 0.f;
    float m = -1e30f, l = 0.f;
    const int kr = kperm(r), kx = kr & 15, vx = r & 15;
    for (int kt = 0; kt < nkt; ++kt) {
        f32x16 X;
#pragma unroll
        for (int i = 0; i < 16; ++i) X[i] = 0.f;
        LAS unsigned char* kb_ = lds + (32 * kt + kr) * 256;
#pragma unroll
        for (int s = 0; s < 8; ++s) { const bf16x8 kf = *(const LAS bf16x8*)(kb_ + (((2 * s + hh) ^ kx) << 4)); X = MFMA32(kf, qf[s], X); }
        float mx = -1e30f;
#pragma unroll
        for (int i = 0; i < 16; ++i) { float x = X[i] * MOBA_SCALE; if (kt == diag && (32 * kt + (i & 7) + 8 * hh + 16 * (i >> 3)) > qloc) x = -1e30f; X[i] = x; mx = fmaxf(mx, x); }
        mx = fmaxf(mx, __shfl_xor(mx, 32));
        const float mn = fmaxf(m, mx), alpha = __expf(m - mn);
        l *= alpha;
#pragma unroll
        for (int dt = 0; dt < 4; ++dt)
#pragma unroll
            for (int i = 0; i < 16; ++i) acc[dt][i] *= alpha;
        float P[16];
#pragma unroll
        for (int i = 0; i < 16; ++i) { const float p = (X[i] > -1e29f) ? __expf(X[i] - mn) : 0.f; P[i] = p; l += p; }
        m = mn;
#pragma unroll
        for (int s2 = 0; s2 < 2; ++s2) { const bf16x8 pf = pack8(P + 8 * s2);
#pragma unroll
            for (int dt = 0; dt < 4; ++dt) { const bf16x8 vf = *(const LAS bf16x8*)(lds + 65536 + (32 * dt + r) * 512 + (((4 * kt + 2 * s2 + hh) ^ vx) << 4)); acc[dt] = MFMA32(vf, pf, acc[dt]); } }
    }
    l += __shfl_xor(l, 32);
    m_out = m; l_out = l;
}
constexpr int MOBA_SEGS = 9, MOBA_ITEMS_PER_HEAD = 98, MOBA_ITEMS = 8 * MOBA_ITEMS_PER_HEAD;
__device__ __forceinline__ void moba_gather(const bf16* Z, const bf16* ZT, const unsigned* SEL, bf16* PO, float* PLSE, unsigned* qctr, LAS unsigned char* lds) {
    int tid_ = threadIdx.x; asm volatile("" : "+v"(tid_));
    const int tid = tid_, lane = tid & 63, wave = __builtin_amdgcn_readfirstlane(tid >> 6), r = lane & 31, hh = lane >> 5;
    LAS unsigned* cntp = (LAS unsigned*)(lds + LDS_MISC + 2048); LAS unsigned* lst = (LAS unsigned*)(lds + LDS_MISC + 4096);
    LAS unsigned* itp = (LAS unsigned*)(lds + LDS_MISC + 2048 + 64);
    for (;;) {
        __syncthreads();
        if (tid == 0) *itp = __hip_atomic_fetch_add(qctr, 1u, __ATOMIC_RELAXED, __HIP_MEMORY_SCOPE_AGENT);
        asm volatile("s_waitcnt vmcnt(0) lgkmcnt(0)" ::: "memory"); __syncthreads();
        const int it = (int)*itp; if (it >= MOBA_ITEMS) break;
        const int h = it & 7; int k = it >> 3, seg = 0, sa = 1, sb = 2;
        if (k < 76) { for (;;) { const int cnt = (sa < sb - 1) ? sa : sb - 1; if (k < cnt) break; k -= cnt; ++seg; sa = sb; sb = (seg < 3) ? sb + 1 : (seg < 5 ? sb + 2 : (seg < 7 ? sb + 4 : sb + 8)); } }
        else { k -= 76; for (;;) { const int cnt = (sb - 1 > sa) ? sb - 1 - sa : 0; if (k < cnt) break; k -= cnt; ++seg; sa = sb; sb = (seg < 3) ? sb + 1 : (seg < 5 ? sb + 2 : (seg < 7 ? sb + 4 : sb + 8)); } k += sa; }
        const int n = k, qa = (sa > n + 1) ? sa : n + 1;
        __syncthreads();
        moba_stage(Z, ZT, h, n, lds, tid);
        for (int base = qa * 256; base < sb * 256; base += 1024) {
            if (tid == 0) *cntp = 0u;
            asm volatile("s_waitcnt lgkmcnt(0)" ::: "memory"); __syncthreads();
#pragma unroll
            for (int sub = 0; sub < 2; ++sub) { const int t = base + sub * 512 + tid; int slot = -1;
                if (t < sb * 256) { const unsigned sel = SEL[(size_t)h * T_SEQ + t]; slot = ((sel & 0xffu) == (unsigned)n) ? 0 : ((((sel >> 8) & 0xffu) == (unsigned)n) ? 1 : ((((sel >> 16) & 0xffu) == (unsigned)n) ? 2 : -1)); }
                const unsigned long long bal = __ballot(slot >= 0); const int nb = __popcll(bal);
                unsigned wbase = 0u; if (lane == 0 && nb) wbase = __hip_atomic_fetch_add(cntp, (unsigned)nb, __ATOMIC_RELAXED, __HIP_MEMORY_SCOPE_WORKGROUP);
                wbase = __builtin_amdgcn_readfirstlane(wbase);
                if (slot >= 0) lst[wbase + __popcll(bal & ((1ull << lane) - 1ull))] = (unsigned)t | ((unsigned)slot << 16); }
            asm volatile("s_waitcnt lgkmcnt(0)" ::: "memory"); __syncthreads();
            const int count = (int)*cntp;
            for (int tb = wave * 32; tb < count; tb += 256) {
                const bool live = (tb + r) < count; const unsigned ent = lst[live ? tb + r : tb];
                const size_t tq = ent & 0xffffu; const int slot = (int)(ent >> 16);
                f32x16 acc[4]; float m, l;
                moba_tile(Z, lds, h, 8, -1, tq, 0, r, hh, acc, m, l);
                const float inv = 1.f / l;
                if (live) { bf16* po = PO + (((size_t)tq * 8 + h) * 3 + slot) * 128;
#pragma unroll
                    for (int dt = 0; dt < 4; ++dt)
#pragma unroll
                        for (int gq = 0; gq < 4; ++gq) *(uint2*)(po + 32 * dt + 8 * gq + 4 * hh) = make_uint2(pk_bf16(acc[dt][4 * gq] * inv, acc[dt][4 * gq + 1] * inv), pk_bf16(acc[dt][4 * gq + 2] * inv, acc[dt][4 * gq + 3] * inv));
                    if (hh == 0) PLSE[((size_t)tq * 8 + h) * 3 + slot] = m + __logf(l); }
            }
            __syncthreads();
        }
    }
    __syncthreads();
}
__device__ __forceinline__ void moba_own(const bf16* Z, const bf16* ZT, const bf16* PO, const float* PLSE, bf16* YB, LAS unsigned char* lds) {
    int tid_ = threadIdx.x; asm volatile("" : "+v"(tid_));
    const int tid = tid_, lane = tid & 63, wave = __builtin_amdgcn_readfirstlane(tid >> 6), r = lane & 31, hh = lane >> 5;
    for (int it = blockIdx.x; it < 256; it += gridDim.x) { const int h = it >> 5, qb = it & 31, kd = wave;
        __syncthreads();
        moba_stage(Z, ZT, h, qb, lds, tid);
        asm volatile("s_waitcnt lgkmcnt(0)" ::: "memory"); __syncthreads();
        const size_t tq = (size_t)qb * 256 + 32 * kd + r; const int qloc = 32 * kd + r;
        f32x16 acc[4]; float m, l;
        moba_tile(Z, lds, h, kd + 1, kd, tq, qloc, r, hh, acc, m, l);
        const float* pl = PLSE + (tq * 8 + h) * 3; const float e0 = pl[0], e1 = pl[1], e2 = pl[2];
        const float M = fmaxf(fmaxf(m, e0), fmaxf(e1, e2));
        const float wo = __expf(m - M), w0 = __expf(e0 - M), w1 = __expf(e1 - M), w2 = __expf(e2 - M), inv = 1.f / (l * wo + w0 + w1 + w2);
        const bf16* po = PO + ((tq * 8 + h) * 3) * 128;
#pragma unroll
        for (int dt = 0; dt < 4; ++dt)
#pragma unroll
            for (int gq = 0; gq < 4; ++gq) { const int d0 = 32 * dt + 8 * gq + 4 * hh;
                float o0 = acc[dt][4 * gq] * wo, o1 = acc[dt][4 * gq + 1] * wo, o2 = acc[dt][4 * gq + 2] * wo, o3 = acc[dt][4 * gq + 3] * wo;
                if (w0 > 0.f) { const uint2 p = *(const uint2*)(po + d0); o0 += w0 * lo_bf(p.x); o1 += w0 * hi_bf(p.x); o2 += w0 * lo_bf(p.y); o3 += w0 * hi_bf(p.y); }
                if (w1 > 0.f) { const uint2 p = *(const uint2*)(po + 128 + d0); o0 += w1 * lo_bf(p.x); o1 += w1 * hi_bf(p.x); o2 += w1 * lo_bf(p.y); o3 += w1 * hi_bf(p.y); }
                if (w2 > 0.f) { const uint2 p = *(const uint2*)(po + 256 + d0); o0 += w2 * lo_bf(p.x); o1 += w2 * hi_bf(p.x); o2 += w2 * lo_bf(p.y); o3 += w2 * hi_bf(p.y); }
                *(uint2*)(YB + tq * 1024 + h * 128 + d0) = make_uint2(pk_bf16(o0 * inv, o1 * inv), pk_bf16(o2 * inv, o3 * inv)); }
    }
    __syncthreads();
}

typedef const __attribute__((address_space(4))) MegaArgs* KArgs;
#define KP() ({ KArgs kp_ = kp0; asm volatile("" : "+s"(kp_)); kp_; })
__global__ void __launch_bounds__(512, 2) mega(MegaArgs a) {
    extern __shared__ __attribute__((aligned(16))) unsigned char lds_raw[];
    LAS unsigned char* lds = (LAS unsigned char*)lds_raw;
    volatile LAS unsigned* MISC = (volatile LAS unsigned*)(lds + LDS_MISC);
    for (int u = threadIdx.x; u < (LDS_BYTES - LDS_MISC) / 4; u += 512) ((LAS unsigned*)(lds + LDS_MISC))[u] = 0u;
    __syncthreads();
    const KArgs kp0 = (KArgs)__builtin_amdgcn_kernarg_segment_ptr();
    XcdBarrier bar = xcd_barrier_post((unsigned*)(a.ws + WS_CTL) + CW_BAR + a.li * XCD_BAR_WORDS, MISC + 8);
    const int G_ = (int)gridDim.x, c_ = (int)blockIdx.x;
#define IT(f) (KP()->items[it].f)
#define PH(k) (IT(p_lo) <= (k) && (k) < IT(p_hi))
    if (a.do_pro) { convert_range(kp0, lds, 0, CVT_PRO, c_, G_);
        phase_xinit(a.in[0], (float*)(a.ws + WS_X), (bf16*)(a.ws + WS_HN), (float*)(a.ws + WS_SCR + SC_SSQ)); xcd_barrier(bar); }
    for (int it = 0; it < kp0->n_items; ++it) {
        const int l = IT(l), hf = IT(hf), half = hf & 1;
        if (PH(1)) { KArgs kp = KP(); unsigned char* ws = kp->ws; unsigned char* lw = ws + WS_W + (size_t)l * LW_STRIDE;
            pg8::Gemm g{(const bf16*)(ws + WS_HN), (const bf16*)(lw + (half ? LW_GU2 : LW_GU1)), T_SEQ, NGU, DM}; pg8::StaticOrder S; S.init(T_SEQ, NGU, G_, c_);
            PG8_LAS float* tab = (PG8_LAS float*)(lds + LDS_MISC + 1024); int panel = -1; { pg8::Unit u0; if (S.next(0, u0)) { panel = u0.pm; pg8::rstd_table((const float*)(ws + WS_SCR + SC_SSQ), tab, panel, (int)threadIdx.x); } }
            pg8::EpiSwiGLU E{(bf16*)(ws + WS_HID), (const float*)(ws + WS_SCR + SC_SSQ), tab, DFF, panel}; pg8::gemm_phase<pg8::EpiSwiGLU, pg8::StaticOrder, true, true>(lds, g, S, E);
            { const int rem = ((T_SEQ / 256) * (NGU / 256)) % G_, q = 3 * l + (half ? 2 : 0), hi = cvt_slot_hi(q) < CVT_TOTAL ? cvt_slot_hi(q) : CVT_TOTAL;
              if (!(hf & 2) && rem && c_ >= rem && cvt_slot_lo(q) < hi) { KArgs kq = KP(); convert_range(kq, lds, cvt_slot_lo(q), hi, c_ - rem, G_ - rem); } }
            xcd_barrier(bar); }
        if (PH(2)) { KArgs kp = KP(); unsigned char* ws = kp->ws; unsigned char* lw = ws + WS_W + (size_t)l * LW_STRIDE;
            pg8::Gemm g{(const bf16*)(ws + WS_HID), (const bf16*)(lw + (half ? LW_D2 : LW_D1)), T_SEQ, DM, DFF}; pg8::StaticOrder S; S.init(T_SEQ, DM, G_, c_);
            pg8::EpiResAdd E{(float*)(ws + WS_X), (bf16*)(ws + WS_HN), (float*)(ws + WS_SCR + SC_SSQ), DM, (hf & 2) ? 0.f : 0.5f}; pg8::gemm_phase<pg8::EpiResAdd, pg8::StaticOrder, true, true>(lds, g, S, E); xcd_barrier(bar); }
        if (half == 0) {
            if (PH(4)) { KArgs kp = KP(); unsigned char* ws = kp->ws; unsigned char* lw = ws + WS_W + (size_t)l * LW_STRIDE;
                pg8::Gemm g{(const bf16*)(ws + WS_HN), (const bf16*)(lw + LW_IN), T_SEQ, NZP, DM}; pg8::ZOrder S; S.init(T_SEQ, NZP, G_, c_);
                PG8_LAS float* tab = (PG8_LAS float*)(lds + LDS_MISC + 1024); int panel = -1; { pg8::Unit u0; if (S.next(0, u0)) { panel = (u0.aux == 2) ? u0.pn : u0.pm; pg8::rstd_table((const float*)(ws + WS_SCR + SC_SSQ), tab, panel, (int)threadIdx.x); } }
                pg8::EpiZ E{(bf16*)(ws + WS_Z), (float*)(ws + WS_G), (bf16*)(ws + WS_ZT), (const float*)(ws + WS_SCR + SC_SSQ), tab, NZ, T_SEQ, panel, 0}; pg8::gemm_phase<pg8::EpiZ, pg8::ZOrder, true, true>(lds, g, S, E);
                { const int rem = ((T_SEQ / 256) * (NZP / 256)) % G_, q = 3 * l + 1, hi = cvt_slot_hi(q) < CVT_TOTAL ? cvt_slot_hi(q) : CVT_TOTAL;
                  if (!(hf & 2) && rem && c_ >= rem && cvt_slot_lo(q) < hi) { KArgs kq = KP(); convert_range(kq, lds, cvt_slot_lo(q), hi, c_ - rem, G_ - rem); } }
                xcd_barrier(bar); }
            if (PH(5)) {
#if MIX_MOBA
                { KArgs kp = KP(); unsigned char* ws = kp->ws; moba_kmean((const bf16*)(ws + WS_Z), (float*)(ws + WS_SCR + SC_KM)); }
#endif
#if MIX_ML
                { KArgs kp = KP(); unsigned char* ws = kp->ws; ml_ktrans((const bf16*)(ws + WS_Z), (bf16*)(ws + WS_SCR + SC_AKT), lds); }
#endif
#if MIX_LRU
                { KArgs kp = KP(); unsigned char* ws = kp->ws; unsigned char* lw = ws + WS_W + (size_t)l * LW_STRIDE;
                  lru_pass<1>((const bf16*)(ws + WS_Z), (const bf16*)(lw + LW_LRU), kp->in[10] + (size_t)l * 4096, kp->in[11] + (size_t)l * 1024, kp->in[13] + (size_t)l * 1024, kp->in[15] + (size_t)l * 1024, kp->in[16] + (size_t)l * 1024,
                              (float2*)(ws + WS_SCR + SC_CARRY), (bf16*)(ws + WS_YC), lds); }
#endif
                xcd_barrier(bar); }
            if (PH(6)) {
#if MIX_MOBA
                { KArgs kp = KP(); unsigned char* ws = kp->ws; unsigned char* sc = ws + WS_SCR; moba_select((const bf16*)(ws + WS_Z), (const float*)(sc + SC_KM), (unsigned*)(sc + SC_SEL), (float*)(sc + SC_PLSE), lds); }
#endif
#if MIX_ML
                { KArgs kp = KP(); unsigned char* ws = kp->ws; unsigned char* sc = ws + WS_SCR;
                  ml_local((const bf16*)(ws + WS_ZT), (const bf16*)(sc + SC_AKT), (const float*)(ws + WS_G), kp->in[7] + l * 4, kp->in[8] + l * 4, (float*)(sc + SC_LST), (float*)(sc + SC_NL), (float2*)(sc + SC_BG), lds); }
#endif
#if MIX_LRU
                { KArgs kp = KP(); unsigned char* ws = kp->ws; unsigned char* lw = ws + WS_W + (size_t)l * LW_STRIDE;
                  lru_pass<2>((const bf16*)(ws + WS_Z), (const bf16*)(lw + LW_LRU), kp->in[10] + (size_t)l * 4096, kp->in[11] + (size_t)l * 1024, kp->in[13] + (size_t)l * 1024, kp->in[15] + (size_t)l * 1024, kp->in[16] + (size_t)l * 1024,
                              (float2*)(ws + WS_SCR + SC_CARRY), (bf16*)(ws + WS_YC), lds); }
#endif
                xcd_barrier(bar); }
            if (PH(7)) {
#if MIX_MOBA
                { KArgs kp = KP(); unsigned char* ws = kp->ws; unsigned char* sc = ws + WS_SCR; moba_gather((const bf16*)(ws + WS_Z), (const bf16*)(ws + WS_ZT), (const unsigned*)(sc + SC_SEL), (bf16*)(sc + SC_PO), (float*)(sc + SC_PLSE), (unsigned*)(ws + WS_CTL) + CW_Q + it, lds); }
#endif
#if MIX_ML
                { KArgs kp = KP(); unsigned char* sc = kp->ws + WS_SCR;
                  ml_scan((const float*)(sc + SC_LST), (const float*)(sc + SC_NL), (const float2*)(sc + SC_BG), (bf16*)(sc + SC_CST), (float*)(sc + SC_NST), (float*)(sc + SC_MST)); }
#endif
                xcd_barrier(bar); }
            if (PH(8)) {
#if MIX_MOBA
                { KArgs kp = KP(); unsigned char* ws = kp->ws; unsigned char* sc = ws + WS_SCR; moba_own((const bf16*)(ws + WS_Z), (const bf16*)(ws + WS_ZT), (const bf16*)(sc + SC_PO), (const float*)(sc + SC_PLSE), (bf16*)(ws + WS_YB), lds); }
#endif
#if MIX_ML
                { KArgs kp = KP(); unsigned char* ws = kp->ws; unsigned char* sc = ws + WS_SCR;
                  ml_out((const bf16*)(ws + WS_Z), (const bf16*)(ws + WS_ZT), (const float*)(ws + WS_G), kp->in[7] + l * 4, kp->in[8] + l * 4, (const bf16*)(sc + SC_CST), (const float*)(sc + SC_NST), (const float*)(sc + SC_MST),
                         kp->in[9] + (size_t)l * 1024, (bf16*)(ws + WS_YA), lds); }
#endif
                xcd_barrier(bar); }
            if (PH(9)) { KArgs kp = KP(); unsigned char* ws = kp->ws; unsigned char* lw = ws + WS_W + (size_t)l * LW_STRIDE;
                pg8::Gemm g{(const bf16*)(ws + WS_YA), (const bf16*)(lw + LW_UPA), T_SEQ, DM, 1024}; pg8::MergeOrder S; S.init(T_SEQ, DM, G_, c_); S.astride = SZ_Y / 2; S.bstride = SZ_WUP / 2;
                pg8::EpiMerge E{(bf16*)(ws + WS_MG), (const bf16*)(ws + WS_Z) + Z_GA, DM, NZ, 2048, 0}; pg8::gemm_phase<pg8::EpiMerge, pg8::MergeOrder, true, true>(lds, g, S, E); xcd_barrier(bar); }
            if (PH(10)) { KArgs kp = KP(); unsigned char* ws = kp->ws; unsigned char* lw = ws + WS_W + (size_t)l * LW_STRIDE;
                pg8::Gemm g{(const bf16*)(ws + WS_MG), (const bf16*)(lw + LW_OUT), T_SEQ, DM, DM}; pg8::StaticOrder S; S.init(T_SEQ, DM, G_, c_);
                pg8::EpiResAdd E{(float*)(ws + WS_X), (bf16*)(ws + WS_HN), (float*)(ws + WS_SCR + SC_SSQ), DM, (hf & 2) ? 0.f : 1.0f}; pg8::gemm_phase<pg8::EpiResAdd, pg8::StaticOrder, true, true>(lds, g, S, E); xcd_barrier(bar); }
        }
    }
    if (a.do_fin) phase_final((const bf16*)(a.ws + WS_HN), a.in[25], a.out);
#undef PH
#undef IT
}
extern "C" void kernel_launch(void* const* d_in, const int* in_sizes, int n_in, void* d_out, int out_size, void* d_ws, size_t ws_size, hipStream_t stream) {
    if (n_in != 26 || out_size != T_SEQ * DM || ws_size < WS_END) { fprintf(stderr, "kernel_launch: unexpected problem (n_in %d out %d ws %zu need %zu)\n", n_in, out_size, ws_size, (size_t)WS_END); return; }
    static int grid = 0;
    if (!grid) { int dev = 0, cus = 0, per_cu = 0; (void)hipGetDevice(&dev); (void)hipDeviceGetAttribute(&cus, hipDeviceAttributeMultiprocessorCount, dev);
        (void)hipFuncSetAttribute((const void*)mega, hipFuncAttributeMaxDynamicSharedMemorySize, LDS_BYTES);
        if (hipOccupancyMaxActiveBlocksPerMultiprocessor(&per_cu, (const void*)mega, 512, LDS_BYTES) != hipSuccess || per_cu < 1) fprintf(stderr, "kernel_launch: occupancy query reports %d blocks per CU\n", per_cu);
        (void)hipGetLastError();
        grid = 256; if (cus != 256) fprintf(stderr, "kernel_launch: built for 256 CUs (one workgroup per CU), device reports %d\n", cus); }
    unsigned char* ws = (unsigned char*)d_ws;
    (void)hipMemsetAsync(ws + WS_CTL, 0, CTL_BYTES, stream);
    MegaArgs a; memset(&a, 0, sizeof a); for (int i = 0; i < 26; ++i) a.in[i] = (const float*)d_in[i]; a.out = (float*)d_out; a.ws = ws;
    a.do_pro = 1; a.do_fin = 1; a.li = 0; int n = 0;
    for (int l = 0; l < NLAYER; ++l) {
        a.items[n++] = PItem{l, 0, 0, 11};
#ifdef DUP_LO
        a.items[n++] = PItem{l, 2 | DUP_HF, DUP_LO, DUP_HI};
#endif
        a.items[n++] = PItem{l, 1, 0, 11}; }
    a.n_items = n;
    hipLaunchKernelGGL(mega, dim3(grid), dim3(512), LDS_BYTES, stream, a);
}
```

Baseline: 7.962 ms.

## Prefetch global loads ahead of use across merge epilogue, mLSTM output, and MoBA combine

The merge GEMM epilogue now software-pipelines its gate and old-value loads two steps ahead through a three-slot buffer. In ml_out, the next LDS stage is loaded into registers before each barrier and stored to LDS afterward, replacing the blocking stage-then-barrier pattern. Gain and normaliser vectors move into LDS, output gates are loaded early, and MoBA's partial outputs are loaded all at once with branchless selects. The weight-conversion loop always issues its next load and defers the gate scaling, and __restrict__ is added throughout. The intent is to hide global-memory latency behind compute, at the cost of higher register pressure and some redundant loads.

```diff
diff --git a/kernel.hip b/kernel.hip
--- a/kernel.hip
+++ b/kernel.hip
@@ -182,22 +182,24 @@
     bf16_t* MG; const bf16_t* Zg; int ldm; int ldz; int gstride; int pad;
     __device__ __forceinline__ void operator()(const f32x4 (&acc)[2][2][4][2], const Unit& u, int wr, int wc, int fr, int fq) const {
         const int row0 = u.pm * BM + wr * 64 + fr, col0 = u.pn * BM + wc * 32 + 8 * fq; const bool first = (u.aux == 0); const bf16_t* zg = Zg + (size_t)u.aux * gstride;
-#pragma unroll
-        for (int ai = 0; ai < 2; ++ai)
-#pragma unroll
-            for (int m = 0; m < 4; ++m) { const size_t r = (size_t)(row0 + ai * HALF + m * 16);
-#pragma unroll
-                for (int bj = 0; bj < 2; ++bj) { const int c = col0 + bj * HALF;
-                    const u32x4 gz = *(const u32x4*)(zg + r * ldz + c);
-                    u32x4 old = (u32x4){0u, 0u, 0u, 0u}; if (!first) old = *(const u32x4*)(MG + r * ldm + c);
-                    float o[8];
-#pragma unroll
-                    for (int j = 0; j < 4; ++j) { const unsigned gw = gz[j], ow = old[j];
-                        const float g0 = __uint_as_float(gw << 16), g1 = __uint_as_float(gw & 0xffff0000u), o0 = __uint_as_float(ow << 16), o1 = __uint_as_float(ow & 0xffff0000u);
-                        const float a0 = acc[ai][bj][m][j >> 1][(j & 1) * 2], a1 = acc[ai][bj][m][j >> 1][(j & 1) * 2 + 1];
-                        o[2 * j] = o0 + fast_sigmoid(g0) * a0; o[2 * j + 1] = o1 + fast_sigmoid(g1) * a1; }
-                    u32x4 w; w.x = cvt_pk_bf16(o[0], o[1]); w.y = cvt_pk_bf16(o[2], o[3]); w.z = cvt_pk_bf16(o[4], o[5]); w.w = cvt_pk_bf16(o[6], o[7]);
-                    *(u32x4*)(MG + r * ldm + c) = w; } }
+        u32x4 gzb[3], odb[3];
+#define MG_LOAD(st, b) do { const size_t r_ = (size_t)(row0 + ((st) >> 3) * HALF + (((st) >> 1) & 3) * 16); const int c_ = col0 + ((st) & 1) * HALF; \
+            gzb[b] = *(const u32x4*)(zg + r_ * ldz + c_); odb[b] = (u32x4){0u, 0u, 0u, 0u}; if (!first) odb[b] = *(const u32x4*)(MG + r_ * ldm + c_); } while (0)
+        MG_LOAD(0, 0); MG_LOAD(1, 1);
+#pragma unroll
+        for (int st = 0; st < 16; ++st) { const int ai = st >> 3, m = (st >> 1) & 3, bj = st & 1;
+            if (st + 2 < 16) MG_LOAD(st + 2, (st + 2) % 3);
+            const size_t r = (size_t)(row0 + ai * HALF + m * 16); const int c = col0 + bj * HALF;
+            const u32x4 gz = gzb[st % 3], old = odb[st % 3];
+            float o[8];
+#pragma unroll
+            for (int j = 0; j < 4; ++j) { const unsigned gw = gz[j], ow = old[j];
+                const float g0 = __uint_as_float(gw << 16), g1 = __uint_as_float(gw & 0xffff0000u), o0 = __uint_as_float(ow << 16), o1 = __uint_as_float(ow & 0xffff0000u);
+                const float a0 = acc[ai][bj][m][j >> 1][(j & 1) * 2], a1 = acc[ai][bj][m][j >> 1][(j & 1) * 2 + 1];
+                o[2 * j] = o0 + fast_sigmoid(g0) * a0; o[2 * j + 1] = o1 + fast_sigmoid(g1) * a1; }
+            u32x4 w; w.x = cvt_pk_bf16(o[0], o[1]); w.y = cvt_pk_bf16(o[2], o[3]); w.z = cvt_pk_bf16(o[4], o[5]); w.w = cvt_pk_bf16(o[6], o[7]);
+            *(u32x4*)(MG + r * ldm + c) = w; }
+#undef MG_LOAD
     }
 };
 struct MergeOrder : StaticOrder {
@@ -448,14 +450,12 @@
 #pragma unroll
     for (int i = 0; i < 16; ++i) g[i] = t.gs[4 * i];
 #pragma unroll
-    for (int i = 0; i < 16; ++i) g[i] = (g[i] * t.gm + (1.f - t.gm)) * t.sc;
-#pragma unroll
     for (int i = 0; i < 16; ++i) v[i] = __builtin_nontemporal_load((const f32x4w*)(t.sp + (size_t)(4 * i) * t.Nsrc));
 }
 __device__ __forceinline__ void conv_finish(const ConvTile& t, const f32x4w (&v)[16], const float (&gg)[16], LAS unsigned short* tl, int lane) {
     const int nl = (lane & 15) * 4;
 #pragma unroll
-    for (int i = 0; i < 16; ++i) { const float g = gg[i];
+    for (int i = 0; i < 16; ++i) { const float g = (gg[i] * t.gm + (1.f - t.gm)) * t.sc;
         LAS unsigned* w = (LAS unsigned*)(tl + (4 * i + (lane >> 4)) * 66 + nl); w[0] = pk_bf16(v[i][0] * g, v[i][1] * g); w[1] = pk_bf16(v[i][2] * g, v[i][3] * g); }
     asm volatile("s_waitcnt lgkmcnt(0)" ::: "memory");
     const int kc = (lane & 7) * 8;
@@ -474,13 +474,14 @@
     f32x4w va[16], vb[16]; float ga[16], gb[16];
     ConvTile ta = conv_desc(a, it, lane), tb = ta; conv_load(ta, va, ga);
     for (;;) {
-        const bool nb = (it + stride) < t_hi; if (nb) { tb = conv_desc(a, it + stride, lane); conv_load(tb, vb, gb); }
+        const bool nb = (it + stride) < t_hi; tb = conv_desc(a, nb ? it + stride : it, lane); conv_load(tb, vb, gb);
         conv_finish(ta, va, ga, tl, lane);
         if (!nb) break;
-        const bool na = (it + 2 * stride) < t_hi; if (na) { ta = conv_desc(a, it + 2 * stride, lane); conv_load(ta, va, ga); }
+        it += stride;
+        const bool na = (it + stride) < t_hi; ta = conv_desc(a, na ? it + stride : it, lane); conv_load(ta, va, ga);
         conv_finish(tb, vb, gb, tl, lane);
         if (!na) break;
-        it += 2 * stride;
+        it += stride;
     }
 }
 constexpr int CVT_PRO = 8704, CVT_GU = 9600, CVT_Z = 7400, CVT_TOTAL = NLAYER * CT_LAYER;
@@ -556,8 +557,8 @@
     return (x > -0.25f) ? p : (1.f - a_half * a_half);
 }
 #define LRU_BAR() do { asm volatile("s_waitcnt vmcnt(0) lgkmcnt(0)" ::: "memory"); __builtin_amdgcn_s_barrier(); asm volatile("" ::: "memory"); } while (0)
-template <int PASS> __device__ __forceinline__ void lru_pass(const bf16* Z, const bf16* LW, const float* cw_g, const float* cb_g, const float* b_a, const float* b_x, const float* lam,
-                                                              float2* CARRY, bf16* YC, LAS unsigned char* lds) {
+template <int PASS> __device__ __forceinline__ void lru_pass(const bf16* __restrict__ Z, const bf16* __restrict__ LW, const float* __restrict__ cw_g, const float* __restrict__ cb_g, const float* __restrict__ b_a, const float* __restrict__ b_x, const float* __restrict__ lam,
+                                                              float2* __restrict__ CARRY, bf16* __restrict__ YC, LAS unsigned char* lds) {
     int tid_ = threadIdx.x; asm volatile("" : "+v"(tid_));
     const int tid = tid_, lane = tid & 63, wave = __builtin_amdgcn_readfirstlane(tid >> 6), r = lane & 31, hh = lane >> 5, jt = wave & 3, th = wave >> 2;
     LAS unsigned short* RAW = (LAS unsigned short*)lds; LAS unsigned char* XC = lds + 36864; LAS unsigned short* GT = (LAS unsigned short*)(lds + 69632);
@@ -669,7 +670,7 @@
     const float s1 = lf0 + lf1, inc = wave_incl_sum(s1, lane), excl = inc - s1;
     ChunkGates g; g.b0 = excl + lf0; g.b1 = inc; g.Bc = __builtin_bit_cast(float, __builtin_amdgcn_readlane(__builtin_bit_cast(int, inc), 63)); g.a0 = ip0 - g.b0; g.a1 = ip1 - g.b1; return g;
 }
-__device__ __forceinline__ void ml_ktrans(const bf16* Z, bf16* AKT, LAS unsigned char* lds) {
+__device__ __forceinline__ void ml_ktrans(const bf16* __restrict__ Z, bf16* __restrict__ AKT, LAS unsigned char* lds) {
     int tid_ = threadIdx.x; asm volatile("" : "+v"(tid_));
     const int lane = tid_ & 63, wave = __builtin_amdgcn_readfirstlane(tid_ >> 6), gw = blockIdx.x * 8 + wave, nw = gridDim.x * 8;
     LAS unsigned short* tl = (LAS unsigned short*)(lds + wave * 16384);
@@ -695,7 +696,18 @@
     for (int i = 0; i < 8; ++i) { const int idx = tid + 512 * i, row = idx / CHUNKS, c = idx % CHUNKS; *(LAS u32x4v*)(dst + row * (CHUNKS * 16) + ((c ^ (row & 15)) << 4)) = v[i]; }
 }
 #define ML_BAR() do { asm volatile("s_waitcnt vmcnt(0) lgkmcnt(0)" ::: "memory"); __builtin_amdgcn_s_barrier(); asm volatile("" ::: "memory"); } while (0)
-__device__ __forceinline__ void ml_local(const bf16* ZT, const bf16* AKT, const float* G, const float* b_i, const float* b_f, float* __restrict__ LST, float* __restrict__ NL, float2* __restrict__ BG, LAS unsigned char* lds) {
+template <int CHUNKS> __device__ __forceinline__ void ml_load(u32x4v (&v)[8], const bf16* src, size_t row_stride, int tid) {
+    asm volatile("" : "+v"(tid));
+#pragma unroll
+    for (int i = 0; i < 8; ++i) { const int idx = tid + 512 * i, row = idx / CHUNKS, c = idx % CHUNKS; v[i] = *(const u32x4v*)(src + (size_t)row * row_stride + c * 8); }
+}
+template <int CHUNKS> __device__ __forceinline__ void ml_store(LAS unsigned char* dst, const u32x4v (&v)[8], int tid) {
+    asm volatile("" : "+v"(tid));
+#pragma unroll
+    for (int i = 0; i < 8; ++i) { const int idx = tid + 512 * i, row = idx / CHUNKS, c = idx % CHUNKS; *(LAS u32x4v*)(dst + row * (CHUNKS * 16) + ((c ^ (row & 15)) << 4)) = v[i]; }
+}
+#define ML_BAR_L() do { asm volatile("s_waitcnt lgkmcnt(0)" ::: "memory"); __builtin_amdgcn_s_barrier(); asm volatile("" ::: "memory"); } while (0)
+__device__ __forceinline__ void ml_local(const bf16* __restrict__ ZT, const bf16* __restrict__ AKT, const float* __restrict__ G, const float* __restrict__ b_i, const float* __restrict__ b_f, float* __restrict__ LST, float* __restrict__ NL, float2* __restrict__ BG, LAS unsigned char* lds) {
     int tid_ = threadIdx.x; asm volatile("" : "+v"(tid_));
     const int tid = tid_, lane = tid & 63, wave = __builtin_amdgcn_readfirstlane(tid >> 6), r = lane & 31, hh = lane >> 5, it = wave;
     LAS float* wl = (LAS float*)(lds + LDS_MISC + 12288);
@@ -761,21 +773,25 @@
         }
     }
 }
-__device__ __forceinline__ void ml_out(const bf16* Z, const bf16* ZT, const float* G, const float* b_i, const float* b_f, const bf16* CST, const float* NST, const float* MST, const float* gain, bf16* YA, LAS unsigned char* lds) {
+__device__ __forceinline__ void ml_out(const bf16* __restrict__ Z, const bf16* __restrict__ ZT, const float* __restrict__ G, const float* __restrict__ b_i, const float* __restrict__ b_f, const bf16* __restrict__ CST, const float* __restrict__ NST, const float* __restrict__ MST, const float* __restrict__ gain, bf16* __restrict__ YA, LAS unsigned char* lds) {
     int tid_ = threadIdx.x; asm volatile("" : "+v"(tid_));
     const int tid = tid_, lane = tid & 63, wave = __builtin_amdgcn_readfirstlane(tid >> 6), r = lane & 31, hh = lane >> 5, qt = wave >> 1, dvh = wave & 1;
     LAS float* al = (LAS float*)(lds + LDS_MISC + 12288);
     LAS float* xch = (LAS float*)(lds + LDS_MISC + 1024);
+    LAS float* gl = (LAS float*)(lds + LDS_MISC + 2048); LAS float* nl = (LAS float*)(lds + LDS_MISC + 3072);
     LAS unsigned char* TA = lds; LAS unsigned char* TB = lds + 65536;
     const int x = r & 15, kr = kperm(r), kx = kr & 15;
     for (int u = blockIdx.x; u < ML_NC * 4; u += gridDim.x) { const int c = u >> 2, h = u & 3, tok0 = c * ML_L;
         ML_BAR();
         ml_stage<32>(TA, Z + (size_t)tok0 * NZ + Z_AQ + h * 256, NZ, tid);
         ml_stage<16>(TB, CST + (size_t)(c * 4 + h) * 65536, 256, tid);
+        { int t_ = tid; asm volatile("" : "+v"(t_)); if (t_ < 256) gl[t_] = gain[h * 256 + t_]; else nl[t_ - 256] = NST[(size_t)(c * 4 + h) * 256 + t_ - 256]; }
         if (wave == 0) { const ChunkGates cg = chunk_gates(G, b_i[h], b_f[h], tok0, h, lane);
             const float pm1 = fmaxf(cg.a0, cg.a1), inc = wave_incl_max(pm1, lane); float ex = __shfl_up(inc, 1); if (lane == 0) ex = -INFINITY;
             al[2 * lane] = cg.a0; al[2 * lane + 1] = cg.a1; al[128 + 2 * lane] = fmaxf(ex, cg.a0); al[128 + 2 * lane + 1] = inc; al[256 + 2 * lane] = cg.b0; al[256 + 2 * lane + 1] = cg.b1; }
-        ML_BAR();
+        u32x4v pre[8];
+        ml_load<16>(pre, CST + (size_t)(c * 4 + h) * 65536 + 128, 256, tid);
+        ML_BAR_L();
         const float mc = MST[h * ML_NC + c];
         const int tq = 32 * qt + r; const size_t tglob = (size_t)tok0 + tq;
         const float Mt = fmaxf(mc, al[128 + tq]), wi = __expf(mc - Mt), emt = __expf(-(al[256 + tq] + Mt));
@@ -784,16 +800,16 @@
         for (int dt = 0; dt < 4; ++dt)
 #pragma unroll
             for (int i = 0; i < 16; ++i) acc[dt][i] = 0.f;
-        const float* nrow = NST + (size_t)(c * 4 + h) * 256 + 8 * hh;
+        const LAS float* nrow = nl + 8 * hh;
         float qn = 0.f;
 #pragma unroll
         for (int half = 0; half < 2; ++half) {
-            if (half == 1) { ML_BAR(); ml_stage<16>(TB, CST + (size_t)(c * 4 + h) * 65536 + 128, 256, tid); ML_BAR(); }
+            if (half == 1) { ML_BAR_L(); ml_store<16>(TB, pre, tid); ml_load<32>(pre, Z + (size_t)tok0 * NZ + Z_AK + h * 256, NZ, tid); ML_BAR_L(); }
 #pragma unroll 2
             for (int s8 = 0; s8 < 8; ++s8) { const int s = 8 * half + s8;
                 const u32x4v qr = *(const LAS u32x4v*)(TA + tq * 512 + (((2 * s + hh) ^ x) << 4)); const bf16x8 qf = __builtin_bit_cast(bf16x8, qr);
-                const float4 n0 = *(const float4*)(nrow + 16 * s), n1 = *(const float4*)(nrow + 16 * s + 4);
-                qn += lo_bf(qr[0]) * n0.x + hi_bf(qr[0]) * n0.y + lo_bf(qr[1]) * n0.z + hi_bf(qr[1]) * n0.w + lo_bf(qr[2]) * n1.x + hi_bf(qr[2]) * n1.y + lo_bf(qr[3]) * n1.z + hi_bf(qr[3]) * n1.w;
+                const f32x4v n0 = *(const LAS f32x4v*)(nrow + 16 * s), n1 = *(const LAS f32x4v*)(nrow + 16 * s + 4);
+                qn += lo_bf(qr[0]) * n0[0] + hi_bf(qr[0]) * n0[1] + lo_bf(qr[1]) * n0[2] + hi_bf(qr[1]) * n0[3] + lo_bf(qr[2]) * n1[0] + hi_bf(qr[2]) * n1[1] + lo_bf(qr[3]) * n1[2] + hi_bf(qr[3]) * n1[3];
 #pragma unroll
                 for (int dt = 0; dt < 4; ++dt) { const bf16x8 cf = *(const LAS bf16x8*)(TB + (128 * dvh + 32 * dt + r) * 256 + (((2 * s8 + hh) ^ x) << 4)); acc[dt] = MFMA32(cf, qf, acc[dt]); }
             }
@@ -803,7 +819,7 @@
         for (int dt = 0; dt < 4; ++dt)
 #pragma unroll
             for (int i = 0; i < 16; ++i) acc[dt][i] *= wi;
-        ML_BAR(); ml_stage<32>(TB, Z + (size_t)tok0 * NZ + Z_AK + h * 256, NZ, tid); ML_BAR();
+        ML_BAR_L(); ml_store<32>(TB, pre, tid); ml_load<16>(pre, ZT + (size_t)(ZT_AV + h * 256) * T_SEQ + tok0, T_SEQ, tid); ML_BAR_L();
         bf16x8 pf[4][2]; float dsum = 0.f;
 #pragma unroll
         for (int kt = 0; kt < 4; ++kt) { if (kt <= qt) {
@@ -819,7 +835,10 @@
                 for (int e = 0; e < 8; ++e) { const float av = (e < 4) ? a0[e & 3] : a1[e & 3]; const float p = (s0 + e <= tq) ? X[8 * g8 + e] * __expf(av - Mt) : 0.f; P[8 * g8 + e] = p; dsum += p; } }
             pf[kt][0] = pack8(P); pf[kt][1] = pack8(P + 8); } }
         dsum += __shfl_xor(dsum, 32);
-        ML_BAR(); ml_stage<16>(TB, ZT + (size_t)(ZT_AV + h * 256) * T_SEQ + tok0, T_SEQ, tid); ML_BAR();
+        ML_BAR_L(); ml_store<16>(TB, pre, tid); ML_BAR_L();
+        uint2 ow[16];
+#pragma unroll
+        for (int j = 0; j < 16; ++j) ow[j] = *(const uint2*)(Z + tglob * NZ + Z_AO + h * 256 + 128 * dvh + 32 * (j >> 2) + 8 * (j & 3) + 4 * hh);
 #pragma unroll
         for (int kt = 0; kt < 4; ++kt) { if (kt <= qt) {
 #pragma unroll
@@ -840,15 +859,15 @@
         for (int dt = 0; dt < 4; ++dt)
 #pragma unroll
             for (int gq = 0; gq < 4; ++gq) { const int dv0 = 128 * dvh + 32 * dt + 8 * gq + 4 * hh;
-                const uint2 ow = *(const uint2*)(Z + tglob * NZ + Z_AO + h * 256 + dv0); const float4 gg = *(const float4*)(gain + h * 256 + dv0);
-                const float y0 = sigmoidf_(lo_bf(ow.x)) * acc[dt][4 * gq] * rs * gg.x, y1 = sigmoidf_(hi_bf(ow.x)) * acc[dt][4 * gq + 1] * rs * gg.y,
-                            y2 = sigmoidf_(lo_bf(ow.y)) * acc[dt][4 * gq + 2] * rs * gg.z, y3 = sigmoidf_(hi_bf(ow.y)) * acc[dt][4 * gq + 3] * rs * gg.w;
+                const uint2 o2 = ow[4 * dt + gq]; const f32x4v gg = *(const LAS f32x4v*)(gl + dv0);
+                const float y0 = sigmoidf_(lo_bf(o2.x)) * acc[dt][4 * gq] * rs * gg[0], y1 = sigmoidf_(hi_bf(o2.x)) * acc[dt][4 * gq + 1] * rs * gg[1],
+                            y2 = sigmoidf_(lo_bf(o2.y)) * acc[dt][4 * gq + 2] * rs * gg[2], y3 = sigmoidf_(hi_bf(o2.y)) * acc[dt][4 * gq + 3] * rs * gg[3];
                 *(uint2*)(YA + tglob * 1024 + h * 256 + dv0) = make_uint2(pk_bf16(y0, y1), pk_bf16(y2, y3)); }
     }
     ML_BAR();
 }
 constexpr float MOBA_SCALE = 0.08838834764831845f;
-__device__ __forceinline__ void moba_kmean(const bf16* Z, float* KMP) {
+__device__ __forceinline__ void moba_kmean(const bf16* __restrict__ Z, float* __restrict__ KMP) {
     int tid_ = threadIdx.x; asm volatile("" : "+v"(tid_));
     const int lane = tid_ & 63, wave = __builtin_amdgcn_readfirstlane(tid_ >> 6), gw = blockIdx.x * 8 + wave, nw = gridDim.x * 8;
     for (int u = gw; u < 512; u += nw) { const int h = u >> 6, n = (u >> 1) & 31, half = u & 1; float s[8];
@@ -868,7 +887,7 @@
     const int ni3 = b2 ? i2 : (b3 ? n : i3), ni2 = b1 ? i1 : (b2 ? n : i2), ni1 = b1 ? n : i1;
     v1 = nv1; v2 = nv2; v3 = nv3; i1 = ni1; i2 = ni2; i3 = ni3;
 }
-__device__ __forceinline__ void moba_select(const bf16* Z, const float* KM, unsigned* SEL, float* PLSE, LAS unsigned char* lds) {
+__device__ __forceinline__ void moba_select(const bf16* __restrict__ Z, const float* __restrict__ KM, unsigned* __restrict__ SEL, float* __restrict__ PLSE, LAS unsigned char* lds) {
     int tid_ = threadIdx.x; asm volatile("" : "+v"(tid_));
     const int lane = tid_ & 63, wave = __builtin_amdgcn_readfirstlane(tid_ >> 6), r = lane & 31, hh = lane >> 5, gw = blockIdx.x * 8 + wave, nw = gridDim.x * 8;
     for (int u = gw; u < 2048; u += nw) { const int h = u & 7, t0 = (u >> 3) * 32, qb = t0 >> 8; const size_t t = (size_t)t0 + r;
@@ -899,7 +918,7 @@
             if (i3 == 255) pl[2] = -INFINITY; }
     }
 }
-__device__ __forceinline__ void moba_stage(const bf16* Z, const bf16* ZT, int h, int kb, LAS unsigned char* lds, int tid) {
+__device__ __forceinline__ void moba_stage(const bf16* __restrict__ Z, const bf16* __restrict__ ZT, int h, int kb, LAS unsigned char* lds, int tid) {
     asm volatile("" : "+v"(tid));
     u32x4v kv[8], vv[8];
 #pragma unroll
@@ -911,7 +930,7 @@
 #pragma unroll
     for (int i = 0; i < 8; ++i) { const int idx = tid + 512 * i, row = idx >> 5, c = idx & 31; *(LAS u32x4v*)(lds + 65536 + row * 512 + ((c ^ (row & 15)) << 4)) = vv[i]; }
 }
-__device__ __forceinline__ void moba_tile(const bf16* Z, LAS unsigned char* lds, int h, int nkt, int diag, size_t tq, int qloc, int r, int hh, f32x16 (&acc)[4], float& m_out, float& l_out) {
+__device__ __forceinline__ void moba_tile(const bf16* __restrict__ Z, LAS unsigned char* lds, int h, int nkt, int diag, size_t tq, int qloc, int r, int hh, f32x16 (&acc)[4], float& m_out, float& l_out) {
     bf16x8 qf[8];
     const bf16* qp = Z + tq * NZ + Z_BQ + h * 128 + 8 * hh;
 #pragma unroll
@@ -952,7 +971,7 @@
     m_out = m; l_out = l;
 }
 constexpr int MOBA_SEGS = 9, MOBA_ITEMS_PER_HEAD = 98, MOBA_ITEMS = 8 * MOBA_ITEMS_PER_HEAD;
-__device__ __forceinline__ void moba_gather(const bf16* Z, const bf16* ZT, const unsigned* SEL, bf16* PO, float* PLSE, unsigned* qctr, LAS unsigned char* lds) {
+__device__ __forceinline__ void moba_gather(const bf16* __restrict__ Z, const bf16* __restrict__ ZT, const unsigned* __restrict__ SEL, bf16* __restrict__ PO, float* __restrict__ PLSE, unsigned* qctr, LAS unsigned char* lds) {
     int tid_ = threadIdx.x; asm volatile("" : "+v"(tid_));
     const int tid = tid_, lane = tid & 63, wave = __builtin_amdgcn_readfirstlane(tid >> 6), r = lane & 31, hh = lane >> 5;
     LAS unsigned* cntp = (LAS unsigned*)(lds + LDS_MISC + 2048); LAS unsigned* lst = (LAS unsigned*)(lds + LDS_MISC + 4096);
@@ -998,7 +1017,7 @@
     }
     __syncthreads();
 }
-__device__ __forceinline__ void moba_own(const bf16* Z, const bf16* ZT, const bf16* PO, const float* PLSE, bf16* YB, LAS unsigned char* lds) {
+__device__ __forceinline__ void moba_own(const bf16* __restrict__ Z, const bf16* __restrict__ ZT, const bf16* __restrict__ PO, const float* __restrict__ PLSE, bf16* __restrict__ YB, LAS unsigned char* lds) {
     int tid_ = threadIdx.x; asm volatile("" : "+v"(tid_));
     const int tid = tid_, lane = tid & 63, wave = __builtin_amdgcn_readfirstlane(tid >> 6), r = lane & 31, hh = lane >> 5;
     for (int it = blockIdx.x; it < 256; it += gridDim.x) { const int h = it >> 5, qb = it & 31, kd = wave;
@@ -1012,14 +1031,19 @@
         const float M = fmaxf(fmaxf(m, e0), fmaxf(e1, e2));
         const float wo = __expf(m - M), w0 = __expf(e0 - M), w1 = __expf(e1 - M), w2 = __expf(e2 - M), inv = 1.f / (l * wo + w0 + w1 + w2);
         const bf16* po = PO + ((tq * 8 + h) * 3) * 128;
+        uint2 pp[3][16];
+#pragma unroll
+        for (int sl = 0; sl < 3; ++sl)
+#pragma unroll
+            for (int j = 0; j < 16; ++j) pp[sl][j] = *(const uint2*)(po + 128 * sl + 32 * (j >> 2) + 8 * (j & 3) + 4 * hh);
 #pragma unroll
         for (int dt = 0; dt < 4; ++dt)
 #pragma unroll
-            for (int gq = 0; gq < 4; ++gq) { const int d0 = 32 * dt + 8 * gq + 4 * hh;
+            for (int gq = 0; gq < 4; ++gq) { const int d0 = 32 * dt + 8 * gq + 4 * hh, j = 4 * dt + gq;
                 float o0 = acc[dt][4 * gq] * wo, o1 = acc[dt][4 * gq + 1] * wo, o2 = acc[dt][4 * gq + 2] * wo, o3 = acc[dt][4 * gq + 3] * wo;
-                if (w0 > 0.f) { const uint2 p = *(const uint2*)(po + d0); o0 += w0 * lo_bf(p.x); o1 += w0 * hi_bf(p.x); o2 += w0 * lo_bf(p.y); o3 += w0 * hi_bf(p.y); }
-                if (w1 > 0.f) { const uint2 p = *(const uint2*)(po + 128 + d0); o0 += w1 * lo_bf(p.x); o1 += w1 * hi_bf(p.x); o2 += w1 * lo_bf(p.y); o3 += w1 * hi_bf(p.y); }
-                if (w2 > 0.f) { const uint2 p = *(const uint2*)(po + 256 + d0); o0 += w2 * lo_bf(p.x); o1 += w2 * hi_bf(p.x); o2 += w2 * lo_bf(p.y); o3 += w2 * hi_bf(p.y); }
+                { const uint2 p = pp[0][j]; const bool on = w0 > 0.f; o0 += on ? w0 * lo_bf(p.x) : 0.f; o1 += on ? w0 * hi_bf(p.x) : 0.f; o2 += on ? w0 * lo_bf(p.y) : 0.f; o3 += on ? w0 * hi_bf(p.y) : 0.f; }
+                { const uint2 p = pp[1][j]; const bool on = w1 > 0.f; o0 += on ? w1 * lo_bf(p.x) : 0.f; o1 += on ? w1 * hi_bf(p.x) : 0.f; o2 += on ? w1 * lo_bf(p.y) : 0.f; o3 += on ? w1 * hi_bf(p.y) : 0.f; }
+                { const uint2 p = pp[2][j]; const bool on = w2 > 0.f; o0 += on ? w2 * lo_bf(p.x) : 0.f; o1 += on ? w2 * hi_bf(p.x) : 0.f; o2 += on ? w2 * lo_bf(p.y) : 0.f; o3 += on ? w2 * hi_bf(p.y) : 0.f; }
                 *(uint2*)(YB + tq * 1024 + h * 128 + d0) = make_uint2(pk_bf16(o0 * inv, o1 * inv), pk_bf16(o2 * inv, o3 * inv)); }
     }
     __syncthreads();
```

Result: no change. 7.941 ms (-0.3%).
